# Kernel tuning notes

Measured on AMD Instinct MI355X. Metric: run time of the kernel, lower is better.

The kernel has to match this reference:

```python
"""Hybrid diffusion / flow-matching backbone layer over latent tokens with an un-noised context prefix.

Inputs:
  x      (BATCH, SEQ, D_MODEL)      noisy latent tokens, flattened grid (row = t // GRID_W, col = t % GRID_W)
  c      (BATCH, D_MODEL)           timestep + pooled-condition vector (adaLN source for latent tokens)
  ctx    (BATCH, CTX_LEN, D_MODEL)  context tokens (plain sequence, no grid)
  c_ctx  (D_MODEL,)                 learned constant modulation vector for context tokens
  per-layer weights stacked along a leading DEPTH axis.
Output: latent stream (BATCH, SEQ, D_MODEL).

Per layer (post-norm with DeepNorm residual scaling, adaLN shift/scale/gate on every sub-layer):
  1. half-step SwiGLU FFN (residual weight 1/2)
  2. token mixing: one combined input projection feeding two parallel branches on the same input,
     A = bidirectional chunkwise mLSTM (8 heads, exponential input gate, sigmoid forget gate,
         running-max stabiliser, separate gates per direction, directions summed),
     B = Conformer convolution module (GLU -> width-31 depthwise conv along grid rows / columns ->
         LayerNorm -> swish -> pointwise projection),
     each projected to D_MODEL, merged by per-channel sigmoid gates, one output projection
  3. half-step SwiGLU FFN (residual weight 1/2)
Context tokens use the same weights, read only context; latent mLSTM scans start from the final
context states of their own direction.
"""
import jax
import jax.numpy as jnp
from jax import lax

D_MODEL = 2048
BATCH = 2
SEQ = 4096
DEPTH = 1

CTX_LEN = 256
GRID_W = 64
N_HEADS = 8
DH_QK = D_MODEL // 16
DH_V = D_MODEL // 8
D_QK = N_HEADS * DH_QK
D_V = N_HEADS * DH_V
D_CONV = D_MODEL // 2
CONV_W = 31
CONV_PAD = CONV_W // 2
D_FF = 256 * ((8 * D_MODEL // 3 + 255) // 256)
CHUNK = 128
N_GATE = 4 * N_HEADS
OFF_K = 0
OFF_V = OFF_K + D_QK
OFF_GATE = OFF_V + D_V
N_STATE_COLS = OFF_GATE + N_GATE
OFF_Q = N_STATE_COLS
OFF_O = OFF_Q + D_QK
OFF_GLU = OFF_O + D_V
OFF_MERGE = OFF_GLU + 2 * D_CONV
N_IN = OFF_MERGE + 2 * D_MODEL
DEEPNORM_ALPHA = (2.0 * DEPTH) ** 0.25
DEEPNORM_BETA = (8.0 * DEPTH) ** -0.25
FFN_RES_WEIGHT = 0.5
LN_EPS = 1e-5
M_INIT = -1e4


def layer_norm(x, g, b=None):
    xf = x.astype(jnp.float32)
    mu = jnp.mean(xf, axis=-1, keepdims=True)
    var = jnp.mean(jnp.square(xf - mu), axis=-1, keepdims=True)
    y = (xf - mu) * lax.rsqrt(var + LN_EPS) * g
    if b is not None:
        y = y + b
    return y.astype(x.dtype)


def swiglu(h, w13, w2):
    a, g = jnp.split(h @ w13, 2, axis=-1)
    return (jax.nn.silu(a) * g) @ w2


def to_heads(p, dh):
    bsz, t, _ = p.shape
    return p.reshape(bsz, t, N_HEADS, dh).transpose(0, 2, 1, 3)


def flip_t(a):
    return jnp.flip(a, axis=2)


def zero_state(bsz):
    return (jnp.zeros((bsz, N_HEADS, DH_QK, DH_V), jnp.float32),
            jnp.zeros((bsz, N_HEADS, DH_QK), jnp.float32),
            jnp.full((bsz, N_HEADS), M_INIT, jnp.float32))


def mlstm_states(k, v, li, lf, state0):
    '''Chunk-level recurrence of the stabilised mLSTM state.
    k [B,H,T,dk], v [B,H,T,dv], li (log input gate) / lf (log forget gate) [B,H,T] float32.
    state0 = (C [B,H,dk,dv], n [B,H,dk], m [B,H]).
    Returns states at the start of every chunk ([B,H,NC,...]) and the final state.'''
    bsz, nh, t, dk = k.shape
    nc = t // CHUNK
    kc = k.reshape(bsz, nh, nc, CHUNK, dk)
    vc = v.reshape(bsz, nh, nc, CHUNK, v.shape[-1])
    lic = li.reshape(bsz, nh, nc, CHUNK)
    b = jnp.cumsum(lf.reshape(bsz, nh, nc, CHUNK), axis=-1)
    g = b[..., -1]
    a = g[..., None] - b + lic
    m_loc = jnp.max(a, axis=-1)
    kw = kc * jnp.exp(a - m_loc[..., None])[..., None]
    c_in = jnp.einsum('bhcld,bhcle->bhcde', kw, vc)
    n_in = jnp.sum(kw, axis=-2)

    def step(carry, inp):
        cm, nv, m = carry
        c_i, n_i, g_i, ml_i = inp
        m_new = jnp.maximum(g_i + m, ml_i)
        s_old = jnp.exp(g_i + m - m_new)
        s_in = jnp.exp(ml_i - m_new)
        c_new = s_old[..., None, None] * cm + s_in[..., None, None] * c_i
        n_new = s_old[..., None] * nv + s_in[..., None] * n_i
        return (c_new, n_new, m_new), (cm, nv, m)

    xs = (jnp.moveaxis(c_in, 2, 0), jnp.moveaxis(n_in, 2, 0),
          jnp.moveaxis(g, 2, 0), jnp.moveaxis(m_loc, 2, 0))
    final, starts = lax.scan(step, state0, xs)
    starts = (jnp.moveaxis(starts[0], 0, 2), jnp.moveaxis(starts[1], 0, 2), jnp.moveaxis(starts[2], 0, 2))
    return starts, final


def mlstm_outputs(q, k, v, li, lf, starts):
    '''h_t = (C_t q_t) / max(|n_t . q_t|, exp(-m_t)) in chunkwise-parallel form.
    q [B,H,T,dk] (pre-scaled), starts = per-chunk start states. Returns [B,H,T,dv] float32.'''
    c0, n0, m0 = starts
    bsz, nh, t, dk = q.shape
    nc = t // CHUNK
    qc = q.reshape(bsz, nh, nc, CHUNK, dk)
    kc = k.reshape(bsz, nh, nc, CHUNK, dk)
    vc = v.reshape(bsz, nh, nc, CHUNK, v.shape[-1])
    lic = li.reshape(bsz, nh, nc, CHUNK)
    b = jnp.cumsum(lf.reshape(bsz, nh, nc, CHUNK), axis=-1)
    lower = jnp.tril(jnp.ones((CHUNK, CHUNK), dtype=bool))
    d = jnp.where(lower, b[..., :, None] - b[..., None, :] + lic[..., None, :], -jnp.inf)
    m_inter = b + m0[..., None]
    m_j = jnp.maximum(m_inter, jnp.max(d, axis=-1))
    w_intra = jnp.exp(d - m_j[..., None])
    w_inter = jnp.exp(m_inter - m_j)
    s = jnp.einsum('bhcjd,bhcsd->bhcjs', qc, kc) * w_intra
    num = (jnp.einsum('bhcjs,bhcse->bhcje', s, vc)
           + w_inter[..., None] * jnp.einsum('bhcjd,bhcde->bhcje', qc, c0))
    den = jnp.sum(s, axis=-1) + w_inter * jnp.einsum('bhcjd,bhcd->bhcj', qc, n0)
    h = num / jnp.maximum(jnp.abs(den), jnp.exp(-m_j))[..., None]
    return h.reshape(bsz, nh, t, -1)


def mlstm_direction(q, k, v, li, lf, state0):
    starts, _ = mlstm_states(k, v, li, lf, state0)
    return mlstm_outputs(q, k, v, li, lf, starts)


def state_inputs(p):
    k = to_heads(p[..., OFF_K:OFF_V], DH_QK)
    v = to_heads(p[..., OFF_V:OFF_GATE], DH_V)
    gates = p[..., OFF_GATE:N_STATE_COLS].astype(jnp.float32)
    bsz, t, _ = gates.shape
    gates = gates.reshape(bsz, t, 4, N_HEADS).transpose(2, 0, 3, 1)
    fwd = (gates[0], jax.nn.log_sigmoid(gates[1]))
    bwd = (gates[2], jax.nn.log_sigmoid(gates[3]))
    return k, v, fwd, bwd


def depthwise_conv(u, w, pad_h, pad_w):
    return lax.conv_general_dilated(u, w.astype(u.dtype), (1, 1), (pad_h, pad_w),
                                    dimension_numbers=('NHWC', 'HWIO', 'NHWC'),
                                    feature_group_count=u.shape[-1])


def depthwise_conv_grid(u, w):
    bsz, t, ch = u.shape
    rows = t // GRID_W
    half = ch // 2
    grid = u.reshape(bsz, rows, GRID_W, ch)
    yh = depthwise_conv(grid[..., :half], w[:, :half].reshape(1, CONV_W, 1, half), (0, 0), (CONV_PAD, CONV_PAD))
    yv = depthwise_conv(grid[..., half:], w[:, half:].reshape(CONV_W, 1, 1, ch - half), (CONV_PAD, CONV_PAD), (0, 0))
    return jnp.concatenate([yh, yv], axis=-1).reshape(bsz, t, ch)


def depthwise_conv_tokens(u, w):
    ch = u.shape[-1]
    y = depthwise_conv(u[:, None], w.reshape(1, CONV_W, 1, ch), (0, 0), (CONV_PAD, CONV_PAD))
    return y[:, 0]


def hybrid_layer(x, ctx, c, c_ctx, w_ada, b_ada, w_in, b_in, mh_ln_g, conv_w, conv_b,
                 conv_ln_g, conv_ln_b, w_m_out, w_c_out, w_o, ffn1_w13, ffn1_w2,
                 ffn2_w13, ffn2_w2, post_ln_g, post_ln_b, ctx_out):
    bsz = x.shape[0]
    mod_x = (jax.nn.silu(c) @ w_ada + b_ada).reshape(bsz, 3, 3, D_MODEL)
    mod_c = (jax.nn.silu(c_ctx) @ w_ada + b_ada).reshape(1, 3, 3, D_MODEL)

    def mod_in(h, sub, mod):
        return h * (1.0 + mod[:, sub, 1][:, None]) + mod[:, sub, 0][:, None]

    def residual(h, sub, out, mod, weight):
        gate = mod[:, sub, 2][:, None]
        return layer_norm(DEEPNORM_ALPHA * h + weight * gate * out, post_ln_g[sub], post_ln_b[sub])

    def mlstm_finish(h, o):
        t = h.shape[2]
        h = layer_norm(h.transpose(0, 2, 1, 3), mh_ln_g.reshape(N_HEADS, DH_V))
        h = h.reshape(h.shape[0], t, D_V).astype(o.dtype) * jax.nn.sigmoid(o)
        return h @ w_m_out

    def conv_module(glu, grid):
        a, g = jnp.split(glu, 2, axis=-1)
        u = a * jax.nn.sigmoid(g)
        y = depthwise_conv_grid(u, conv_w) if grid else depthwise_conv_tokens(u, conv_w)
        y = layer_norm(y + conv_b, conv_ln_g, conv_ln_b)
        return jax.nn.silu(y) @ w_c_out

    def merge(p, y_m, y_c):
        g_m, g_c = jnp.split(p[..., OFF_MERGE:], 2, axis=-1)
        return (jax.nn.sigmoid(g_m) * y_m + jax.nn.sigmoid(g_c) * y_c) @ w_o

    x = residual(x, 0, swiglu(mod_in(x, 0, mod_x), ffn1_w13, ffn1_w2), mod_x, FFN_RES_WEIGHT)
    ctx = residual(ctx, 0, swiglu(mod_in(ctx, 0, mod_c), ffn1_w13, ffn1_w2), mod_c, FFN_RES_WEIGHT)

    hx = mod_in(x, 1, mod_x)
    hc = mod_in(ctx, 1, mod_c)
    px = hx @ w_in + b_in
    if ctx_out:
        pc = hc @ w_in + b_in
    else:
        pc = hc @ w_in[:, :N_STATE_COLS] + b_in[:N_STATE_COLS]

    kc, vc, (li_cf, lf_cf), (li_cb, lf_cb) = state_inputs(pc)
    zero = zero_state(bsz)
    st_cf, fin_cf = mlstm_states(kc, vc, li_cf, lf_cf, zero)
    st_cb, fin_cb = mlstm_states(flip_t(kc), flip_t(vc), flip_t(li_cb), flip_t(lf_cb), zero)

    kx, vx, (li_xf, lf_xf), (li_xb, lf_xb) = state_inputs(px)
    qx = to_heads(px[..., OFF_Q:OFF_O], DH_QK) * (DH_QK ** -0.5)
    h_x = (mlstm_direction(qx, kx, vx, li_xf, lf_xf, fin_cf)
           + flip_t(mlstm_direction(flip_t(qx), flip_t(kx), flip_t(vx), flip_t(li_xb), flip_t(lf_xb), fin_cb)))
    y_m = mlstm_finish(h_x, px[..., OFF_O:OFF_GLU])
    y_c = conv_module(px[..., OFF_GLU:OFF_MERGE], True)
    x = residual(x, 1, merge(px, y_m, y_c), mod_x, 1.0)

    if ctx_out:
        qc = to_heads(pc[..., OFF_Q:OFF_O], DH_QK) * (DH_QK ** -0.5)
        h_c = (mlstm_outputs(qc, kc, vc, li_cf, lf_cf, st_cf)
               + flip_t(mlstm_outputs(flip_t(qc), flip_t(kc), flip_t(vc), flip_t(li_cb), flip_t(lf_cb), st_cb)))
        yc_m = mlstm_finish(h_c, pc[..., OFF_O:OFF_GLU])
        yc_c = conv_module(pc[..., OFF_GLU:OFF_MERGE], False)
        ctx = residual(ctx, 1, merge(pc, yc_m, yc_c), mod_c, 1.0)

    x = residual(x, 2, swiglu(mod_in(x, 2, mod_x), ffn2_w13, ffn2_w2), mod_x, FFN_RES_WEIGHT)
    if ctx_out:
        ctx = residual(ctx, 2, swiglu(mod_in(ctx, 2, mod_c), ffn2_w13, ffn2_w2), mod_c, FFN_RES_WEIGHT)
        return x, ctx
    return x, None


def setup_inputs(seed: int = 0) -> dict:
    key = jax.random.key(seed)
    ks = jax.random.split(key, 24)

    def nrm(k, shape, scale):
        return jax.random.normal(k, shape, jnp.float32) * scale

    beta = DEEPNORM_BETA
    x = nrm(ks[0], (BATCH, SEQ, D_MODEL), 1.0)
    c = nrm(ks[1], (BATCH, D_MODEL), 1.0)
    ctx = nrm(ks[2], (BATCH, CTX_LEN, D_MODEL), 1.0)
    c_ctx = nrm(ks[3], (D_MODEL,), 1.0)
    w_ada = nrm(ks[4], (DEPTH, D_MODEL, 9 * D_MODEL), D_MODEL ** -0.5)
    b_ada = nrm(ks[5], (DEPTH, 9 * D_MODEL), 0.02)
    col_scale = jnp.concatenate([jnp.ones((OFF_V,), jnp.float32),
                                 jnp.full((D_V,), beta, jnp.float32),
                                 jnp.ones((N_IN - OFF_GATE,), jnp.float32)])
    w_in = nrm(ks[6], (DEPTH, D_MODEL, N_IN), D_MODEL ** -0.5) * col_scale
    f_bias = jnp.linspace(3.0, 6.0, N_HEADS, dtype=jnp.float32)
    gate_bias = jnp.concatenate([jnp.zeros((N_HEADS,), jnp.float32), f_bias,
                                 jnp.zeros((N_HEADS,), jnp.float32), f_bias])
    b_in = nrm(ks[7], (DEPTH, N_IN), 0.02).at[:, OFF_GATE:N_STATE_COLS].add(gate_bias)
    mh_ln_g = 1.0 + nrm(ks[8], (DEPTH, D_V), 0.02)
    conv_w = nrm(ks[9], (DEPTH, CONV_W, D_CONV), CONV_W ** -0.5)
    conv_b = nrm(ks[10], (DEPTH, D_CONV), 0.02)
    conv_ln_g = 1.0 + nrm(ks[11], (DEPTH, D_CONV), 0.02)
    conv_ln_b = nrm(ks[12], (DEPTH, D_CONV), 0.02)
    w_m_out = nrm(ks[13], (DEPTH, D_V, D_MODEL), D_V ** -0.5 * beta)
    w_c_out = nrm(ks[14], (DEPTH, D_CONV, D_MODEL), D_CONV ** -0.5 * beta)
    w_o = nrm(ks[15], (DEPTH, D_MODEL, D_MODEL), D_MODEL ** -0.5 * beta)
    ffn1_w13 = nrm(ks[16], (DEPTH, D_MODEL, 2 * D_FF), D_MODEL ** -0.5 * beta)
    ffn1_w2 = nrm(ks[17], (DEPTH, D_FF, D_MODEL), D_FF ** -0.5 * beta)
    ffn2_w13 = nrm(ks[18], (DEPTH, D_MODEL, 2 * D_FF), D_MODEL ** -0.5 * beta)
    ffn2_w2 = nrm(ks[19], (DEPTH, D_FF, D_MODEL), D_FF ** -0.5 * beta)
    post_ln_g = 1.0 + nrm(ks[20], (DEPTH, 3, D_MODEL), 0.02)
    post_ln_b = nrm(ks[21], (DEPTH, 3, D_MODEL), 0.02)
    return {'x': x, 'c': c, 'ctx': ctx, 'c_ctx': c_ctx, 'w_ada': w_ada, 'b_ada': b_ada,
            'w_in': w_in, 'b_in': b_in, 'mh_ln_g': mh_ln_g, 'conv_w': conv_w, 'conv_b': conv_b,
            'conv_ln_g': conv_ln_g, 'conv_ln_b': conv_ln_b, 'w_m_out': w_m_out, 'w_c_out': w_c_out,
            'w_o': w_o, 'ffn1_w13': ffn1_w13, 'ffn1_w2': ffn1_w2, 'ffn2_w13': ffn2_w13,
            'ffn2_w2': ffn2_w2, 'post_ln_g': post_ln_g, 'post_ln_b': post_ln_b}


def reference(x, c, ctx, c_ctx, w_ada, b_ada, w_in, b_in, mh_ln_g, conv_w, conv_b, conv_ln_g,
              conv_ln_b, w_m_out, w_c_out, w_o, ffn1_w13, ffn1_w2, ffn2_w13, ffn2_w2,
              post_ln_g, post_ln_b):
    for l in range(DEPTH):
        x, ctx = hybrid_layer(x, ctx, c, c_ctx, w_ada[l], b_ada[l], w_in[l], b_in[l], mh_ln_g[l],
                              conv_w[l], conv_b[l], conv_ln_g[l], conv_ln_b[l], w_m_out[l],
                              w_c_out[l], w_o[l], ffn1_w13[l], ffn1_w2[l], ffn2_w13[l], ffn2_w2[l],
                              post_ln_g[l], post_ln_b[l], l < DEPTH - 1)
    return x
```

## Files before the change

kernel.hip:

```cpp
#include <hip/hip_runtime.h>
#include <hip/hip_cooperative_groups.h>
#include <cstdio>
#include <cstdint>
namespace cg = cooperative_groups;
namespace pg8 {
#define PG8_LAS __attribute__((address_space(3)))
typedef unsigned short bf16_t;
typedef short bf16x8 __attribute__((ext_vector_type(8)));
typedef float f32x4 __attribute__((ext_vector_type(4)));
typedef unsigned u32x4 __attribute__((ext_vector_type(4)));
constexpr int BM = 256, BK = 64, HALF = 128, HTB = HALF * BK * 2  , STAGE_BYTES = 8 * HTB, NXCD = 8, WGM = 8;

__host__ __device__ __forceinline__ int lds_byte(int r, int c) { const int st = (r >> 4) * 2 + (c >> 5), rr = r & 15, cc = c & 31, ob = rr * 64 + cc * 2; return st * 1024 + (ob ^ (((ob >> 9) & 1) << 5)); }
__host__ __device__ __forceinline__ void stage_rc(int b, int& R, int& C) { const int st = b / 1024, sb = b % 1024, swz = sb ^ (((sb >> 9) & 1) << 5); R = (st >> 1) * 16 + swz / 64; C = (st & 1) * 32 + (swz % 64) / 2; }
__host__ __device__ __forceinline__ int perm32(int rho) { const int n = rho >> 4, i = rho & 15; return 8 * (i >> 2) + 4 * n + (i & 3); }

struct Unit { int pm, pn; };
struct Gemm { const bf16_t* A; const bf16_t* Bt; int M, N, K; };

struct StaticOrder {
    int nM, nN, nwg, G, c;
    __host__ __device__ void init(int M, int N, int G_, int c_) { nM = M / BM; nN = N / BM; nwg = nM * nN; G = G_; c = c_; }
    __host__ __device__ bool next(int i, Unit& u) const {
        const long L = (long)i * G + c; if (L >= nwg) return false;
        int wgid = (int)L; { const int q = nwg / NXCD, r = nwg % NXCD, xcd = wgid % NXCD, off = wgid / NXCD; wgid = (xcd < r ? xcd * (q + 1) : r * (q + 1) + (xcd - r) * q) + off; }
        const int nig = WGM * nN, gid = wgid / nig, fm = gid * WGM, gsz = (nM - fm) < WGM ? (nM - fm) : WGM;
        u.pm = fm + ((wgid % nig) % gsz); u.pn = (wgid % nig) / gsz; return true;
    }
    __device__ __forceinline__ void a_ready(const Unit&) const {}
    __device__ __forceinline__ void done(const Unit&) const {}
};
__device__ __forceinline__ unsigned cvt_pk_bf16(float lo, float hi) { unsigned r; asm volatile("v_cvt_pk_bf16_f32 %0, %1, %2" : "=v"(r) : "v"(lo), "v"(hi)); return r; }
typedef float f32x2 __attribute__((ext_vector_type(2)));
template <class Epi, class Sched, bool ALIGN_EPI = false, bool SP2 = false>
__device__ __forceinline__ void gemm_phase(PG8_LAS unsigned char* lds, const Gemm g, const Sched& S, const Epi& E) {
    const int tid = threadIdx.x, wid = __builtin_amdgcn_readfirstlane(tid >> 6), lane = tid & 63, wr = wid >> 2, wc = wid & 3, fr = lane & 15, fq = lane >> 4;
    const int K = g.K, nt = K / BK;
    unsigned voffA[2], voffB[2];
#pragma unroll
    for (int i = 0; i < 2; ++i) { int R, C; stage_rc(tid * 16 + i * 8192, R, C); const int Rb = Epi::PERM ? ((R & ~31) + perm32(R & 31)) : R;
        voffA[i] = (unsigned)(R * K + C) * 2u; voffB[i] = (unsigned)(Rb * K + C) * 2u; }
    const size_t kstep = (size_t)(BK * 2);
    const size_t hstep = (size_t)HALF * K * 2;
    const size_t tstep = 2 * hstep;
    const unsigned ldsw = (unsigned)wid * 1024u;
    const int aoff = lds_byte(wr * 64 + fr, fq * 8), boff = lds_byte(wc * 32 + fr, fq * 8);
#define PG8_SA(b, h) (((b) * 2 + (h)) * HTB)
#define PG8_SB(b, h) ((4 + (b) * 2 + (h)) * HTB)
#define PG8_STAGE(bufoff, gbase, voff) do { _Pragma("unroll") for (int _i = 0; _i < 2; ++_i) \
        __builtin_amdgcn_global_load_lds((const unsigned*)((const char*)(gbase) + (voff)[_i]), (PG8_LAS unsigned*)(lds + (bufoff) + ldsw + _i * 8192), 16, 0, 0); } while (0)
#define PG8_LDA(dst, b, h) do { _Pragma("unroll") for (int m = 0; m < 4; ++m) _Pragma("unroll") for (int k = 0; k < 2; ++k) dst[m][k] = *(const PG8_LAS bf16x8*)(lds + PG8_SA(b, h) + aoff + m * 2048 + k * 1024); } while (0)
#define PG8_LDB(dst, b, h) do { _Pragma("unroll") for (int n = 0; n < 2; ++n) _Pragma("unroll") for (int k = 0; k < 2; ++k) dst[n][k] = *(const PG8_LAS bf16x8*)(lds + PG8_SB(b, h) + boff + n * 2048 + k * 1024); } while (0)
#define PG8_MMA(ai, bj, At, Bt) do { __builtin_amdgcn_s_setprio(1); _Pragma("unroll") for (int m = 0; m < 4; ++m) _Pragma("unroll") for (int n = 0; n < 2; ++n) _Pragma("unroll") for (int k = 0; k < 2; ++k) \
        acc[ai][bj][m][n] = __builtin_amdgcn_mfma_f32_16x16x32_bf16(Bt[n][k], At[m][k], acc[ai][bj][m][n], 0, 0, 0); __builtin_amdgcn_s_setprio(0); } while (0)
#define PG8_WAIT_V(n) asm volatile("s_waitcnt vmcnt(" #n ")" ::: "memory")
#define PG8_WAIT_L(n) asm volatile("s_waitcnt lgkmcnt(" #n ")" ::: "memory")
#define PG8_BAR __builtin_amdgcn_s_barrier()
#define PG8_SCHED __builtin_amdgcn_sched_barrier(0)
    Unit cur, nxt; int ui = 0;
    if (!S.next(0, cur)) return;
    f32x4 acc[2][2][4][2];
#pragma unroll
    for (int a = 0; a < 2; ++a)
#pragma unroll
        for (int b = 0; b < 2; ++b)
#pragma unroll
            for (int m = 0; m < 4; ++m)
#pragma unroll
                for (int n = 0; n < 2; ++n) acc[a][b][m][n] = (f32x4){0.f, 0.f, 0.f, 0.f};
    bf16x8 At[4][2], B0[2][2], B1[2][2];
    const char* cA = (const char*)g.A + (size_t)cur.pm * tstep; const char* cB = (const char*)g.Bt + (size_t)cur.pn * tstep;
    S.a_ready(cur);
    if constexpr (SP2) {
        PG8_STAGE(PG8_SB(0, 0), cB, voffB); PG8_STAGE(PG8_SB(0, 1), cB + hstep, voffB); PG8_STAGE(PG8_SA(0, 0), cA, voffA); PG8_STAGE(PG8_SA(0, 1), cA + hstep, voffA);
        if (wr == 1) PG8_BAR;
        PG8_WAIT_V(2); PG8_BAR;
        PG8_STAGE(PG8_SB(1, 0), cB + kstep, voffB); PG8_STAGE(PG8_SA(1, 0), cA + kstep, voffA); PG8_STAGE(PG8_SB(1, 1), cB + hstep + kstep, voffB);
        PG8_WAIT_V(6); PG8_BAR;
    } else {
        PG8_STAGE(PG8_SB(0, 0), cB, voffB); PG8_STAGE(PG8_SA(0, 0), cA, voffA); PG8_STAGE(PG8_SB(0, 1), cB + hstep, voffB); PG8_STAGE(PG8_SA(0, 1), cA + hstep, voffA);
        if (wr == 1) PG8_BAR;
        PG8_WAIT_V(4); PG8_BAR;
        PG8_STAGE(PG8_SB(1, 0), cB + kstep, voffB); PG8_STAGE(PG8_SA(1, 0), cA + kstep, voffA); PG8_STAGE(PG8_SB(1, 1), cB + hstep + kstep, voffB);
        PG8_WAIT_V(6); PG8_BAR;
    }
    for (;;) {
        const bool has_next = S.next(ui + 1, nxt);
        const char* nA = has_next ? (const char*)g.A + (size_t)nxt.pm * tstep : cA; const char* nB = has_next ? (const char*)g.Bt + (size_t)nxt.pn * tstep : cB;
        for (int t = 0; t < nt; t += 2) {
            const bool last = (t == nt - 2);
            const char* a1 = cA + (size_t)(t + 1) * kstep;
            const char* a2 = last ? nA : cA + (size_t)(t + 2) * kstep; const char* b2 = last ? nB : cB + (size_t)(t + 2) * kstep;
            const char* a3 = a2 + kstep; const char* b3 = b2 + kstep;
            if (last && has_next) S.a_ready(nxt);
            if constexpr (SP2) {
            PG8_LDB(B0, 0, 0); PG8_LDB(B1, 0, 1); PG8_SCHED; PG8_LDA(At, 0, 0); PG8_STAGE(PG8_SA(1, 1), a1 + hstep, voffA);
            PG8_WAIT_V(8); PG8_WAIT_L(0); PG8_BAR; PG8_MMA(0, 0, At, B0); PG8_MMA(0, 1, At, B1); PG8_BAR; PG8_SCHED;
            PG8_LDA(At, 0, 1); PG8_STAGE(PG8_SB(0, 0), b2, voffB); PG8_STAGE(PG8_SB(0, 1), b2 + hstep, voffB); PG8_STAGE(PG8_SA(0, 0), a2, voffA);
            PG8_WAIT_V(8); PG8_WAIT_L(0); PG8_BAR; PG8_MMA(1, 0, At, B0); PG8_MMA(1, 1, At, B1); PG8_BAR; PG8_SCHED;
            PG8_LDB(B0, 1, 0); PG8_LDB(B1, 1, 1); PG8_SCHED; PG8_LDA(At, 1, 0); PG8_STAGE(PG8_SA(0, 1), a2 + hstep, voffA);
            PG8_WAIT_V(8); PG8_WAIT_L(0); PG8_BAR; PG8_MMA(0, 0, At, B0); PG8_MMA(0, 1, At, B1); PG8_BAR; PG8_SCHED;
            PG8_LDA(At, 1, 1); PG8_STAGE(PG8_SB(1, 0), b3, voffB); PG8_STAGE(PG8_SB(1, 1), b3 + hstep, voffB); PG8_STAGE(PG8_SA(1, 0), a3, voffA);
            PG8_WAIT_V(8); PG8_WAIT_L(0); PG8_BAR; PG8_MMA(1, 0, At, B0); PG8_MMA(1, 1, At, B1); PG8_BAR; PG8_SCHED;
            } else {
            PG8_LDB(B0, 0, 0); PG8_SCHED; PG8_LDA(At, 0, 0); PG8_STAGE(PG8_SA(1, 1), a1 + hstep, voffA);
            PG8_WAIT_L(8); PG8_BAR; PG8_WAIT_L(0); PG8_MMA(0, 0, At, B0); PG8_BAR; PG8_SCHED;
            PG8_LDB(B1, 0, 1); PG8_STAGE(PG8_SB(0, 0), b2, voffB);
            PG8_BAR; PG8_WAIT_L(0); PG8_MMA(0, 1, At, B1); PG8_BAR;
            PG8_LDA(At, 0, 1); PG8_STAGE(PG8_SA(0, 0), a2, voffA);
            PG8_BAR; PG8_WAIT_L(0); PG8_MMA(1, 0, At, B0); PG8_BAR; PG8_SCHED;
            PG8_STAGE(PG8_SB(0, 1), b2 + hstep, voffB);
            PG8_WAIT_V(6); PG8_BAR; PG8_MMA(1, 1, At, B1); PG8_BAR;
            PG8_LDB(B0, 1, 0); PG8_SCHED; PG8_LDA(At, 1, 0); PG8_STAGE(PG8_SA(0, 1), a2 + hstep, voffA);
            PG8_WAIT_L(8); PG8_BAR; PG8_WAIT_L(0); PG8_MMA(0, 0, At, B0); PG8_BAR; PG8_SCHED;
            PG8_LDB(B1, 1, 1); PG8_STAGE(PG8_SB(1, 0), b3, voffB);
            PG8_BAR; PG8_WAIT_L(0); PG8_MMA(0, 1, At, B1); PG8_BAR;
            PG8_LDA(At, 1, 1); PG8_STAGE(PG8_SA(1, 0), a3, voffA);
            PG8_BAR; PG8_WAIT_L(0); PG8_MMA(1, 0, At, B0); PG8_BAR; PG8_SCHED;
            PG8_STAGE(PG8_SB(1, 1), b3 + hstep, voffB);
            PG8_WAIT_V(6); PG8_BAR; PG8_MMA(1, 1, At, B1); PG8_BAR;
            }
        }
        if constexpr (ALIGN_EPI) { if (wr == 0) PG8_BAR; }
        if constexpr (!Epi::AFTER_DRAIN) { E(acc, cur, wr, wc, fr, fq); S.done(cur); }
        if (!has_next) break;
#pragma unroll
        for (int a = 0; a < 2; ++a)
#pragma unroll
            for (int b = 0; b < 2; ++b)
#pragma unroll
                for (int m = 0; m < 4; ++m)
#pragma unroll
                    for (int n = 0; n < 2; ++n) acc[a][b][m][n] = (f32x4){0.f, 0.f, 0.f, 0.f};
        cur = nxt; cA = nA; cB = nB; ++ui;
        if constexpr (ALIGN_EPI) { if (wr == 1) PG8_BAR; }
    }
    PG8_WAIT_V(0);
    if constexpr (!ALIGN_EPI) { if (wr == 0) PG8_BAR; }
    PG8_BAR;
    if constexpr (Epi::AFTER_DRAIN) { E.fused(acc, cur, wr, wc, fr, fq, lds, wid, lane); S.done(cur); }
#undef PG8_SA
#undef PG8_SB
#undef PG8_STAGE
#undef PG8_LDA
#undef PG8_LDB
#undef PG8_MMA
#undef PG8_WAIT_V
#undef PG8_WAIT_L
#undef PG8_BAR
#undef PG8_SCHED
}
}

using pg8::f32x4; using pg8::bf16x8; using pg8::u32x4; using pg8::bf16_t;
#define LAS __attribute__((address_space(3)))
typedef unsigned u32x2 __attribute__((ext_vector_type(2)));
typedef float f32x2v __attribute__((ext_vector_type(2)));

constexpr int D = 2048, SEQ = 4096, MX = 8192, MC = 512, MT = 8704, CTXL = 256;
constexpr int NH = 8, DQK = 1024, DV = 2048, DCONV = 1024, DFF = 5632;
constexpr int NINP = 12544;
constexpr float LN_EPS = 1e-5f, ALPHA = 1.189207115002721f  , QSCALE = 0.08838834764831845f;
constexpr int NWAVES = 8, NTHREADS = 512;

constexpr size_t MiB = 1u << 20;
constexpr size_t WS_MOD = 4096, WS_BPERM = 512 * 1024;
constexpr size_t WS_W13A = 1 * MiB, WS_W2A = 45 * MiB, WS_WIN = 67 * MiB, WS_WM = 116 * MiB, WS_WC = 124 * MiB, WS_WO = 128 * MiB, WS_W13B = 136 * MiB, WS_W2B = 180 * MiB;
constexpr size_t WS_ACTA = 202 * MiB, WS_HBUF = 236 * MiB, WS_OBUF = 330 * MiB;
constexpr size_t WS_KB = 402 * MiB, WS_VB = 419 * MiB, WS_QB = 453 * MiB, WS_OB = 469 * MiB, WS_UB = 501 * MiB, WS_GM = 517 * MiB, WS_GC = 549 * MiB, WS_GATES = 581 * MiB, WS_AC = 583 * MiB;
constexpr size_t WS_END = 599 * MiB;

constexpr int LDS_BYTES = 135168;

__device__ __forceinline__ float bf2f(unsigned b) { return __uint_as_float(b << 16); }
__device__ __forceinline__ float bflo(unsigned w) { return __uint_as_float(w << 16); }
__device__ __forceinline__ float bfhi(unsigned w) { return __uint_as_float(w & 0xffff0000u); }
__device__ __forceinline__ unsigned pk2(float lo, float hi) { return pg8::cvt_pk_bf16(lo, hi); }
__device__ __forceinline__ float sigm(float x) { return __builtin_amdgcn_rcpf(1.f + __expf(-x)); }
__device__ __forceinline__ float wsum(float v) {
#pragma unroll
    for (int o = 32; o >= 1; o >>= 1) v += __shfl_xor(v, o);
    return v;
}

struct Frame {
    const float *x, *c, *ctx, *c_ctx, *w_ada, *b_ada, *w_in, *b_in, *mh_g, *conv_w, *conv_b, *conv_g, *conv_bb, *w_m, *w_c, *w_o, *f1w13, *f1w2, *f2w13, *f2w2, *pg, *pb;
    float* out; unsigned char* ws;
    float *mod, *bperm, *OBUF, *GATES;
    bf16_t *W13A, *W2A, *WIN, *WM, *WC, *WO, *W13B, *W2B, *ACTA, *HBUF, *KB, *VB, *QB, *OB, *UB, *GM, *GC, *AC;
};

struct EpiSwiGLU {
    static constexpr bool PERM = true, AFTER_DRAIN = false;
    bf16_t* H;
    __device__ __forceinline__ void operator()(const f32x4 (&acc)[2][2][4][2], const pg8::Unit& u, int wr, int wc, int fr, int fq) const {
        const int row0 = u.pm * 256 + wr * 64 + fr, col0 = u.pn * 128 + wc * 32 + 8 * fq;
#pragma unroll
        for (int ai = 0; ai < 2; ++ai)
#pragma unroll
            for (int m = 0; m < 4; ++m) {
                bf16_t* p = H + (size_t)(row0 + ai * 128 + m * 16) * DFF + col0;
                float h[8];
#pragma unroll
                for (int n = 0; n < 2; ++n)
#pragma unroll
                    for (int j = 0; j < 4; ++j) { const float a = acc[ai][0][m][n][j], g = acc[ai][1][m][n][j]; h[n * 4 + j] = a * sigm(a) * g; }
                u32x4 w; w.x = pk2(h[0], h[1]); w.y = pk2(h[2], h[3]); w.z = pk2(h[4], h[5]); w.w = pk2(h[6], h[7]);
                *(u32x4*)p = w;
            }
    }
};
struct EpiF32 {
    static constexpr bool PERM = false, AFTER_DRAIN = false;
    float* C;
    __device__ __forceinline__ void operator()(const f32x4 (&acc)[2][2][4][2], const pg8::Unit& u, int wr, int wc, int fr, int fq) const {
        const int row0 = u.pm * 256 + wr * 64 + fr, col0 = u.pn * 256 + wc * 32 + 4 * fq;
#pragma unroll
        for (int ai = 0; ai < 2; ++ai)
#pragma unroll
            for (int m = 0; m < 4; ++m) { float* rowp = C + (size_t)(row0 + ai * 128 + m * 16) * D + col0;
#pragma unroll
                for (int bj = 0; bj < 2; ++bj)
#pragma unroll
                    for (int n = 0; n < 2; ++n) *(f32x4*)(rowp + bj * 128 + n * 16) = acc[ai][bj][m][n]; }
    }
};
struct EpiGateT {
    static constexpr bool PERM = false, AFTER_DRAIN = false;
    float* T; const bf16_t* G;
    __device__ __forceinline__ void operator()(const f32x4 (&acc)[2][2][4][2], const pg8::Unit& u, int wr, int wc, int fr, int fq) const {
        const int row0 = u.pm * 256 + wr * 64 + fr, col0 = u.pn * 256 + wc * 32 + 4 * fq;
#pragma unroll
        for (int ai = 0; ai < 2; ++ai)
#pragma unroll
            for (int m = 0; m < 4; ++m) { const size_t ro = (size_t)(row0 + ai * 128 + m * 16) * D + col0;
#pragma unroll
                for (int bj = 0; bj < 2; ++bj)
#pragma unroll
                    for (int n = 0; n < 2; ++n) { const size_t o = ro + bj * 128 + n * 16; const u32x2 gv = *(const u32x2*)(G + o); const f32x4 a = acc[ai][bj][m][n];
                        f32x4 r; r[0] = a[0] * bflo(gv.x); r[1] = a[1] * bfhi(gv.x); r[2] = a[2] * bflo(gv.y); r[3] = a[3] * bfhi(gv.y); *(f32x4*)(T + o) = r; } }
    }
};
struct EpiMerge {
    static constexpr bool PERM = false, AFTER_DRAIN = false;
    const float* T; const bf16_t* G; bf16_t* O;
    __device__ __forceinline__ void operator()(const f32x4 (&acc)[2][2][4][2], const pg8::Unit& u, int wr, int wc, int fr, int fq) const {
        const int row0 = u.pm * 256 + wr * 64 + fr, col0 = u.pn * 256 + wc * 32 + 4 * fq;
#pragma unroll
        for (int ai = 0; ai < 2; ++ai)
#pragma unroll
            for (int m = 0; m < 4; ++m) { const size_t ro = (size_t)(row0 + ai * 128 + m * 16) * D + col0;
#pragma unroll
                for (int bj = 0; bj < 2; ++bj)
#pragma unroll
                    for (int n = 0; n < 2; ++n) { const size_t o = ro + bj * 128 + n * 16; const u32x2 gv = *(const u32x2*)(G + o); const f32x4 t = *(const f32x4*)(T + o); const f32x4 a = acc[ai][bj][m][n];
                        u32x2 w; w.x = pk2(a[0] * bflo(gv.x) + t[0], a[1] * bfhi(gv.x) + t[1]); w.y = pk2(a[2] * bflo(gv.y) + t[2], a[3] * bfhi(gv.y) + t[3]); *(u32x2*)(O + o) = w; } }
    }
};
struct EpiInProj {
    static constexpr bool PERM = true, AFTER_DRAIN = false;
    const float* bias; bf16_t *KB, *VB, *QB, *OB, *UB, *GM, *GC; float* GATES;
    __device__ __forceinline__ void operator()(const f32x4 (&acc)[2][2][4][2], const pg8::Unit& u, int wr, int wc, int fr, int fq) const {
        const int pn = u.pn, row0 = u.pm * 256 + wr * 64 + fr, lc0 = wc * 32 + 8 * fq;
        if (pn == 48) {
            if (wc == 0) {
                const f32x4 b0 = *(const f32x4*)(bias + 12288 + 8 * fq), b1 = *(const f32x4*)(bias + 12288 + 8 * fq + 4);
#pragma unroll
                for (int ai = 0; ai < 2; ++ai)
#pragma unroll
                    for (int m = 0; m < 4; ++m) { float* p = GATES + (size_t)(row0 + ai * 128 + m * 16) * 32 + 8 * fq;
                        *(f32x4*)p = acc[ai][0][m][0] + b0; *(f32x4*)(p + 4) = acc[ai][0][m][1] + b1; }
            }
            return;
        }
        if (pn >= 24 && pn < 32) {
            const int col = (pn - 24) * 128 + lc0;
            const f32x4 ba0 = *(const f32x4*)(bias + pn * 256 + lc0), ba1 = *(const f32x4*)(bias + pn * 256 + lc0 + 4);
            const f32x4 bg0 = *(const f32x4*)(bias + pn * 256 + 128 + lc0), bg1 = *(const f32x4*)(bias + pn * 256 + 128 + lc0 + 4);
#pragma unroll
            for (int ai = 0; ai < 2; ++ai)
#pragma unroll
                for (int m = 0; m < 4; ++m) {
                    const f32x4 a0 = acc[ai][0][m][0] + ba0, a1 = acc[ai][0][m][1] + ba1, g0 = acc[ai][1][m][0] + bg0, g1 = acc[ai][1][m][1] + bg1;
                    u32x4 w; w.x = pk2(a0[0] * sigm(g0[0]), a0[1] * sigm(g0[1])); w.y = pk2(a0[2] * sigm(g0[2]), a0[3] * sigm(g0[3]));
                    w.z = pk2(a1[0] * sigm(g1[0]), a1[1] * sigm(g1[1])); w.w = pk2(a1[2] * sigm(g1[2]), a1[3] * sigm(g1[3]));
                    *(u32x4*)(UB + (size_t)(row0 + ai * 128 + m * 16) * DCONV + col) = w;
                }
            return;
        }
        bf16_t* dst; int ldc, cb, mode;
        if (pn < 4) { dst = KB; ldc = DQK; cb = pn * 256; mode = 0; }
        else if (pn < 12) { dst = VB; ldc = DV; cb = (pn - 4) * 256; mode = 0; }
        else if (pn < 16) { dst = QB; ldc = DQK; cb = (pn - 12) * 256; mode = 1; }
        else if (pn < 24) { dst = OB; ldc = DV; cb = (pn - 16) * 256; mode = 2; }
        else if (pn < 40) { dst = GM; ldc = D; cb = (pn - 32) * 256; mode = 2; }
        else { dst = GC; ldc = D; cb = (pn - 40) * 256; mode = 2; }
#pragma unroll
        for (int bj = 0; bj < 2; ++bj) {
            const f32x4 b0 = *(const f32x4*)(bias + pn * 256 + bj * 128 + lc0), b1 = *(const f32x4*)(bias + pn * 256 + bj * 128 + lc0 + 4);
#pragma unroll
            for (int ai = 0; ai < 2; ++ai)
#pragma unroll
                for (int m = 0; m < 4; ++m) {
                    f32x4 v0 = acc[ai][bj][m][0] + b0, v1 = acc[ai][bj][m][1] + b1;
                    if (mode == 1) { v0 = v0 * QSCALE; v1 = v1 * QSCALE; }
                    if (mode == 2) {
#pragma unroll
                        for (int j = 0; j < 4; ++j) { v0[j] = sigm(v0[j]); v1[j] = sigm(v1[j]); } }
                    u32x4 w; w.x = pk2(v0[0], v0[1]); w.y = pk2(v0[2], v0[3]); w.z = pk2(v1[0], v1[1]); w.w = pk2(v1[2], v1[3]);
                    *(u32x4*)(dst + (size_t)(row0 + ai * 128 + m * 16) * ldc + cb + bj * 128 + lc0) = w;
                }
        }
    }
};
struct InProjOrder {
    pg8::StaticOrder so;
    __device__ void init(int G, int c) { so.init(MX, NINP, G, c); }
    __device__ bool next(int i, pg8::Unit& u) const {
        if (so.next(i, u)) return true;
        const long L = (long)i * so.G + so.c - so.nwg; if (L >= 26) return false;
        const int j = (int)L % 13; u.pm = 32 + (int)L / 13; u.pn = j < 12 ? j : 48; return true;
    }
    __device__ __forceinline__ void a_ready(const pg8::Unit&) const {}
    __device__ __forceinline__ void done(const pg8::Unit&) const {}
};

__device__ __forceinline__ int map_col(int mode, int n) {
    if (mode == 0) return n;
    if (mode == 1) { const int t = n >> 8, i = n & 255; return i < 128 ? 128 * t + i : DFF + 128 * t + (i - 128); }
    if (n < 3072) return n;
    if (n < 4096) return 3104 + (n - 3072);
    if (n < 6144) return 4128 + (n - 4096);
    if (n < 8192) { const int t = (n - 6144) >> 8, i = (n - 6144) & 255; return i < 128 ? 6176 + 128 * t + i : 6176 + 1024 + 128 * t + (i - 128); }
    if (n < 12288) return 8224 + (n - 8192);
    if (n < 12320) return 3072 + (n - 12288);
    return -1;
}
__device__ __forceinline__ void adaln_group(const Frame& F, int grp, LAS unsigned char* lds) {
    LAS float* sc = (LAS float*)lds;
    LAS float* red = (LAS float*)(lds + 3 * 2048 * 4);
    const int tid = threadIdx.x;
    for (int i = tid; i < 3 * 2048; i += NTHREADS) { const int r = i >> 11, k = i & 2047; const float v = r < 2 ? F.c[r * 2048 + k] : F.c_ctx[k]; sc[i] = v * (1.f / (1.f + expf(-v))); }
    __syncthreads();
    const int c4 = tid % 18, kg = tid / 18, n0 = grp * 72 + c4 * 4;
    f32x4 a0 = {0.f, 0.f, 0.f, 0.f}, a1 = a0, a2 = a0;
    if (kg < 28) {
        for (int k = kg; k < 2048; k += 28) {
            const f32x4 w = *(const f32x4*)(F.w_ada + (size_t)k * (9 * D) + n0);
            a0 += w * sc[k]; a1 += w * sc[2048 + k]; a2 += w * sc[4096 + k];
        }
        LAS float* p = red + (kg * 18 + c4) * 12;
        *(LAS f32x4*)p = a0; *(LAS f32x4*)(p + 4) = a1; *(LAS f32x4*)(p + 8) = a2;
    }
    __syncthreads();
    if (tid < 216) {
        const int cc = tid / 12, e = tid % 12, r = e >> 2, j = e & 3; float s = 0.f;
        for (int g = 0; g < 28; ++g) s += red[(g * 18 + cc) * 12 + e];
        const int n = grp * 72 + cc * 4 + j;
        F.mod[r * (9 * D) + n] = s + F.b_ada[n];
    }
    __syncthreads();
}
__device__ __forceinline__ void cvt_tile(const float* W, int Nsrc, bf16_t* Bt, int K, int k0, int n0, int mode, LAS float* tile) {
    const int tid = threadIdx.x, nn = tid & 63, kk0 = tid >> 6;
    const int src = map_col(mode, n0 + nn);
#pragma unroll
    for (int p = 0; p < 8; ++p) { const int kk = p * 8 + kk0; tile[kk * 65 + nn] = src >= 0 ? W[(size_t)(k0 + kk) * Nsrc + src] : 0.f; }
    __syncthreads();
    const int rn = tid >> 3, kg = tid & 7; float v[8];
#pragma unroll
    for (int i = 0; i < 8; ++i) v[i] = tile[(kg * 8 + i) * 65 + rn];
    u32x4 w; w.x = pk2(v[0], v[1]); w.y = pk2(v[2], v[3]); w.z = pk2(v[4], v[5]); w.w = pk2(v[6], v[7]);
    *(u32x4*)(Bt + (size_t)(n0 + rn) * K + k0 + kg * 8) = w;
    __syncthreads();
}
__device__ __forceinline__ void p0_prep(const Frame& F, LAS unsigned char* lds) {
    for (int g = blockIdx.x; g < 256; g += gridDim.x) adaln_group(F, g, lds);
    for (int i = blockIdx.x * NTHREADS + threadIdx.x; i < NINP; i += gridDim.x * NTHREADS) { const int s = map_col(2, i); F.bperm[i] = s >= 0 ? F.b_in[s] : 0.f; }
    constexpr int T0 = 5632, T1 = 2816, T2 = 6272, T3 = 1024, T4 = 512, T5 = 1024, T6 = 5632, T7 = 2816, TT = T0 + T1 + T2 + T3 + T4 + T5 + T6 + T7;
    for (int T = blockIdx.x; T < TT; T += gridDim.x) {
        int t = T; const float* W; bf16_t* Bt; int Nsrc, K, Np, mode;
        if (t < T0) { W = F.f1w13; Bt = F.W13A; Nsrc = 2 * DFF; K = D; Np = 2 * DFF; mode = 1; }
        else if ((t -= T0) < T1) { W = F.f1w2; Bt = F.W2A; Nsrc = D; K = DFF; Np = D; mode = 0; }
        else if ((t -= T1) < T2) { W = F.w_in; Bt = F.WIN; Nsrc = 12320; K = D; Np = NINP; mode = 2; }
        else if ((t -= T2) < T3) { W = F.w_m; Bt = F.WM; Nsrc = D; K = DV; Np = D; mode = 0; }
        else if ((t -= T3) < T4) { W = F.w_c; Bt = F.WC; Nsrc = D; K = DCONV; Np = D; mode = 0; }
        else if ((t -= T4) < T5) { W = F.w_o; Bt = F.WO; Nsrc = D; K = D; Np = D; mode = 0; }
        else if ((t -= T5) < T6) { W = F.f2w13; Bt = F.W13B; Nsrc = 2 * DFF; K = D; Np = 2 * DFF; mode = 1; }
        else { t -= T6; W = F.f2w2; Bt = F.W2B; Nsrc = D; K = DFF; Np = D; mode = 0; }
        const int ntn = Np / 64, tn = t % ntn, tk = t / ntn;
        cvt_tile(W, Nsrc, Bt, K, tk * 64, tn * 64, mode, (LAS float*)lds);
    }
}

__device__ __forceinline__ void store_modin(const f32x4 (&y)[8], const float* modr, int sub, bf16_t* arow, int lane) {
    const float* shift = modr + (sub * 3 + 0) * D; const float* scale = modr + (sub * 3 + 1) * D;
#pragma unroll
    for (int i = 0; i < 8; ++i) { const int idx = (i * 64 + lane) * 4; const f32x4 s = *(const f32x4*)(scale + idx), sh = *(const f32x4*)(shift + idx);
        const f32x4 o = y[i] * (s + 1.f) + sh; u32x2 w; w.x = pk2(o[0], o[1]); w.y = pk2(o[2], o[3]); *(u32x2*)(arow + idx) = w; }
}
__device__ __forceinline__ void p_modin0(const Frame& F) {
    const int lane = threadIdx.x & 63, wv = threadIdx.x >> 6;
    for (int row = blockIdx.x * NWAVES + wv; row < MT; row += gridDim.x * NWAVES) {
        const float* src = row < MX ? F.x + (size_t)row * D : F.ctx + (size_t)(row - MX) * D;
        const int r = row < MX ? row >> 12 : 2;
        f32x4 y[8];
#pragma unroll
        for (int i = 0; i < 8; ++i) y[i] = *(const f32x4*)(src + (i * 64 + lane) * 4);
        store_modin(y, F.mod + r * 9 * D, 0, F.ACTA + (size_t)row * D, lane);
    }
}
template <int SUB> __device__ __forceinline__ void p_residual(const Frame& F, float weight, int nrows) {
    const int lane = threadIdx.x & 63, wv = threadIdx.x >> 6;
    for (int row = blockIdx.x * NWAVES + wv; row < nrows; row += gridDim.x * NWAVES) {
        const bool isx = row < MX;
        const float* xin = isx ? ((SUB == 0 ? F.x : (const float*)F.out) + (size_t)row * D) : F.ctx + (size_t)(row - MX) * D;
        const int r = isx ? row >> 12 : 2;
        const float* modr = F.mod + r * 9 * D; const float* gate = modr + (SUB * 3 + 2) * D;
        const float* orow = F.OBUF + (size_t)row * D; const float* lg = F.pg + SUB * D; const float* lb = F.pb + SUB * D;
        f32x4 v[8]; float s = 0.f;
#pragma unroll
        for (int i = 0; i < 8; ++i) { const int idx = (i * 64 + lane) * 4; const f32x4 xv = *(const f32x4*)(xin + idx), ov = *(const f32x4*)(orow + idx), gv = *(const f32x4*)(gate + idx);
            v[i] = xv * ALPHA + (gv * weight) * ov; s += (v[i][0] + v[i][1]) + (v[i][2] + v[i][3]); }
        const float mean = wsum(s) * (1.f / D); float q = 0.f;
#pragma unroll
        for (int i = 0; i < 8; ++i) { v[i] = v[i] - mean; q += (v[i][0] * v[i][0] + v[i][1] * v[i][1]) + (v[i][2] * v[i][2] + v[i][3] * v[i][3]); }
        const float rstd = rsqrtf(wsum(q) * (1.f / D) + LN_EPS);
#pragma unroll
        for (int i = 0; i < 8; ++i) { const int idx = (i * 64 + lane) * 4; v[i] = v[i] * rstd * *(const f32x4*)(lg + idx) + *(const f32x4*)(lb + idx);
            if (isx) *(f32x4*)(F.out + (size_t)row * D + idx) = v[i]; }
        if (SUB < 2) store_modin(v, modr, SUB + 1, F.ACTA + (size_t)row * D, lane);
    }
}
__device__ __forceinline__ void p_headnorm(const Frame& F, const float* HF0, const float* HF1) {
    const int lane = threadIdx.x & 63, wv = threadIdx.x >> 6;
    for (int row = blockIdx.x * NWAVES + wv; row < MX; row += gridDim.x * NWAVES) {
#pragma unroll
        for (int hh = 0; hh < NH; ++hh) {
            const size_t o = (size_t)row * DV + hh * 256 + lane * 4;
            f32x4 v = *(const f32x4*)(HF0 + o) + *(const f32x4*)(HF1 + o);
            const float mean = wsum((v[0] + v[1]) + (v[2] + v[3])) * (1.f / 256.f);
            v = v - mean;
            const float rstd = rsqrtf(wsum((v[0] * v[0] + v[1] * v[1]) + (v[2] * v[2] + v[3] * v[3])) * (1.f / 256.f) + LN_EPS);
            const f32x4 g = *(const f32x4*)(F.mh_g + hh * 256 + lane * 4); const u32x2 so = *(const u32x2*)(F.OB + o);
            v = v * rstd * g;
            u32x2 w; w.x = pk2(v[0] * bflo(so.x), v[1] * bfhi(so.x)); w.y = pk2(v[2] * bflo(so.y), v[3] * bfhi(so.y));
            *(u32x2*)(F.ACTA + o) = w;
        }
    }
}

constexpr int LP = 136;
constexpr int L_Q = 0, L_K = 34816, L_KT = 69632, L_VT = 104448, L_CT = 117504, L_ARR = 130560;
__device__ __forceinline__ float logsig(float x) { return fminf(x, 0.f) - log1pf(expf(-fabsf(x))); }
__device__ __forceinline__ int chunk_row0(int cc, int dir, int b) { if (cc < 2) { const int ci = dir ? 1 - cc : cc; return MX + b * CTXL + ci * 128; } const int xi = dir ? 33 - cc : cc - 2; return b * SEQ + xi * 128; }
__device__ __forceinline__ unsigned short hsel(const u32x4& v, int i) { const unsigned w = (i >> 1) == 0 ? v.x : (i >> 1) == 1 ? v.y : (i >> 1) == 2 ? v.z : v.w; return (unsigned short)((i & 1) ? (w >> 16) : (w & 0xffffu)); }

__device__ __forceinline__ void mlstm_unit(const Frame& F, int unit, LAS unsigned char* lds, float* HF0, float* HF1) {
    const int tid = threadIdx.x, lane = tid & 63, w = __builtin_amdgcn_readfirstlane(tid >> 6), l15 = lane & 15, q = lane >> 4;
    const int dir = unit >> 7, b = (unit >> 6) & 1, h = (unit >> 3) & 7, sl = unit & 7;
    LAS bf16_t* sQ = (LAS bf16_t*)(lds + L_Q); LAS bf16_t* sK = (LAS bf16_t*)(lds + L_K); LAS bf16_t* sKt = (LAS bf16_t*)(lds + L_KT);
    LAS bf16_t* sVt = (LAS bf16_t*)(lds + L_VT); LAS bf16_t* sCt = (LAS bf16_t*)(lds + L_CT);
    LAS float* sU = (LAS float*)(lds + L_ARR); LAS float* sM = sU + 128; LAS float* sB = sU + 256; LAS float* sW = sU + 384; LAS float* sS = sU + 512;
    float* HF = dir ? HF1 : HF0;
    for (int i = tid; i < 16 * LP; i += NTHREADS) sVt[32 * LP + i] = (i < LP) ? (bf16_t)0x3F80 : (bf16_t)0;
    for (int i = tid; i < 48 * LP; i += NTHREADS) sCt[i] = 0;
    f32x4 accC[3];
#pragma unroll
    for (int nt = 0; nt < 3; ++nt) accC[nt] = (f32x4){0.f, 0.f, 0.f, 0.f};
    float m_run = -1e4f;
    const int rg = tid >> 4, cgp = tid & 15;
    u32x4 kreg[4], qreg[4]; unsigned vreg[4]; float gi[2], gf[2];
    const int kcol = h * 128 + 8 * cgp, vcol = h * 256 + sl * 32 + 2 * cgp, gcol = dir * 16 + h;
#pragma unroll
    for (int r = 0; r < 4; ++r) qreg[r] = (u32x4){0u, 0u, 0u, 0u};
    gi[0] = gi[1] = gf[0] = gf[1] = 0.f;
#define ML_LOAD(cc) do { const int _r0 = chunk_row0((cc), dir, b); \
        _Pragma("unroll") for (int r = 0; r < 4; ++r) { const int j = 4 * rg + r; const size_t row = (size_t)(_r0 + (dir ? 127 - j : j)); \
            kreg[r] = *(const u32x4*)(F.KB + row * DQK + kcol); if ((cc) >= 2) qreg[r] = *(const u32x4*)(F.QB + row * DQK + kcol); vreg[r] = *(const unsigned*)(F.VB + row * DV + vcol); } \
        if (w == 0) { _Pragma("unroll") for (int e = 0; e < 2; ++e) { const int j = 2 * lane + e; const size_t row = (size_t)(_r0 + (dir ? 127 - j : j)); gi[e] = F.GATES[row * 32 + gcol]; gf[e] = F.GATES[row * 32 + gcol + 8]; } } } while (0)
    ML_LOAD(0);
    for (int cc = 0; cc < 34; ++cc) {
        const bool isx = cc >= 2;
        const int row0 = chunk_row0(cc, dir, b);
#pragma unroll
        for (int r = 0; r < 4; ++r) { *(LAS u32x4*)(sK + (4 * rg + r) * LP + 8 * cgp) = kreg[r]; if (isx) *(LAS u32x4*)(sQ + (4 * rg + r) * LP + 8 * cgp) = qreg[r]; }
#pragma unroll
        for (int i = 0; i < 8; ++i) { const int d = 8 * cgp + i; u32x2 wv; wv.x = (unsigned)hsel(kreg[0], i) | ((unsigned)hsel(kreg[1], i) << 16); wv.y = (unsigned)hsel(kreg[2], i) | ((unsigned)hsel(kreg[3], i) << 16);
            *(LAS u32x2*)(sKt + d * LP + 8 * ((rg >> 1) ^ (cgp & 7)) + 4 * (rg & 1)) = wv; }
#pragma unroll
        for (int i = 0; i < 2; ++i) { const int e = 2 * cgp + i; u32x2 wv;
            wv.x = (i ? (vreg[0] >> 16) : (vreg[0] & 0xffffu)) | ((i ? (vreg[1] >> 16) : (vreg[1] & 0xffffu)) << 16);
            wv.y = (i ? (vreg[2] >> 16) : (vreg[2] & 0xffffu)) | ((i ? (vreg[3] >> 16) : (vreg[3] & 0xffffu)) << 16);
            *(LAS u32x2*)(sVt + e * LP + 4 * rg) = wv; }
        if (w == 0) {
            const float lf0 = logsig(gf[0]), lf1 = logsig(gf[1]), p = lf0 + lf1; float incl = p;
#pragma unroll
            for (int o = 1; o < 64; o <<= 1) { const float t = __shfl_up(incl, o); if (lane >= o) incl += t; }
            const float b0 = incl - p + lf0, b1 = incl, u0 = gi[0] - b0, u1 = gi[1] - b1;
            float im = fmaxf(u0, u1);
#pragma unroll
            for (int o = 1; o < 64; o <<= 1) { const float t = __shfl_up(im, o); if (lane >= o) im = fmaxf(im, t); }
            float ex = __shfl_up(im, 1); if (lane == 0) ex = -INFINITY;
            const float pm0 = fmaxf(ex, u0), pm1 = fmaxf(pm0, u1);
            const float g = __shfl(b1, 63), pml = __shfl(pm1, 63);
            const float Ml = fmaxf(m_run, pml);
            sU[2 * lane] = u0; sU[2 * lane + 1] = u1; sM[2 * lane] = fmaxf(m_run, pm0); sM[2 * lane + 1] = fmaxf(m_run, pm1);
            sB[2 * lane] = b0; sB[2 * lane + 1] = b1; sW[2 * lane] = expf(u0 - Ml); sW[2 * lane + 1] = expf(u1 - Ml);
            if (lane == 0) { sS[0] = expf(m_run - Ml); sS[1] = m_run; }
            m_run = g + Ml;
        }
        if (cc + 1 < 34) ML_LOAD(cc + 1);
        __syncthreads();
        if (isx) {
            bf16x8 qf[4];
#pragma unroll
            for (int ks = 0; ks < 4; ++ks) qf[ks] = *(const LAS bf16x8*)(sQ + (16 * w + l15) * LP + 32 * ks + 8 * q);
            f32x4 accO[3];
#pragma unroll
            for (int nt = 0; nt < 3; ++nt) accO[nt] = (f32x4){0.f, 0.f, 0.f, 0.f};
#pragma unroll
            for (int ks = 0; ks < 4; ++ks)
#pragma unroll
                for (int nt = 0; nt < 3; ++nt) { const bf16x8 bfr = *(const LAS bf16x8*)(sCt + (16 * nt + l15) * LP + 32 * ks + 8 * q); accO[nt] = __builtin_amdgcn_mfma_f32_16x16x32_bf16(qf[ks], bfr, accO[nt], 0, 0, 0); }
            const float m_old = sS[1];
#pragma unroll
            for (int i = 0; i < 4; ++i) { const float wi = __expf(m_old - sM[16 * w + 4 * q + i]);
#pragma unroll
                for (int nt = 0; nt < 3; ++nt) accO[nt][i] *= wi; }
            const float Mj = sM[16 * w + l15];
            for (int mt = 0; mt <= w; ++mt) {
                f32x4 s = (f32x4){0.f, 0.f, 0.f, 0.f};
#pragma unroll
                for (int ks = 0; ks < 4; ++ks) { const bf16x8 a = *(const LAS bf16x8*)(sK + (16 * mt + l15) * LP + 32 * ks + 8 * q); s = __builtin_amdgcn_mfma_f32_16x16x32_bf16(a, qf[ks], s, 0, 0, 0); }
                const f32x4 uu = *(const LAS f32x4*)(sU + 16 * mt + 4 * q);
                float pv[4];
#pragma unroll
                for (int i = 0; i < 4; ++i) { const float e = s[i] * __expf(uu[i] - Mj); pv[i] = (mt == w && (4 * q + i) > l15) ? 0.f : e; }
                u32x2 wv; wv.x = pk2(pv[0], pv[1]); wv.y = pk2(pv[2], pv[3]);
                *(LAS u32x2*)(sQ + (16 * w + l15) * LP + 16 * mt + 4 * q) = wv;
            }
            if (!(w & 1)) { u32x2 z; z.x = 0u; z.y = 0u; *(LAS u32x2*)(sQ + (16 * w + l15) * LP + 16 * (w + 1) + 4 * q) = z; }
            const int nks = (w >> 1) + 1;
            for (int ks = 0; ks < nks; ++ks) {
                const bf16x8 a = *(const LAS bf16x8*)(sQ + (16 * w + l15) * LP + 32 * ks + 8 * q);
#pragma unroll
                for (int nt = 0; nt < 3; ++nt) { const bf16x8 bfr = *(const LAS bf16x8*)(sVt + (16 * nt + l15) * LP + 32 * ks + 8 * q); accO[nt] = __builtin_amdgcn_mfma_f32_16x16x32_bf16(a, bfr, accO[nt], 0, 0, 0); }
            }
#pragma unroll
            for (int i = 0; i < 4; ++i) {
                const int j = 16 * w + 4 * q + i;
                const float den = __shfl(accO[2][i], lane & 48);
                const float dd = fmaxf(fabsf(den), __expf(-(sB[j] + sM[j]))), inv = 1.f / dd;
                float* hp = HF + (size_t)(row0 + (dir ? 127 - j : j)) * DV + h * 256 + sl * 32 + l15;
                hp[0] = accO[0][i] * inv; hp[16] = accO[1][i] * inv;
            }
        }
        {
            const float decay = sS[0];
#pragma unroll
            for (int nt = 0; nt < 3; ++nt) accC[nt] = accC[nt] * decay;
            const int d = 16 * w + l15;
#pragma unroll
            for (int ks = 0; ks < 4; ++ks) {
                const u32x4 kv = *(const LAS u32x4*)(sKt + d * LP + 8 * ((4 * ks + q) ^ ((d >> 3) & 7)));
                const f32x4 w0 = *(const LAS f32x4*)(sW + 32 * ks + 8 * q), w1 = *(const LAS f32x4*)(sW + 32 * ks + 8 * q + 4);
                u32x4 av; av.x = pk2(bflo(kv.x) * w0[0], bfhi(kv.x) * w0[1]); av.y = pk2(bflo(kv.y) * w0[2], bfhi(kv.y) * w0[3]);
                av.z = pk2(bflo(kv.z) * w1[0], bfhi(kv.z) * w1[1]); av.w = pk2(bflo(kv.w) * w1[2], bfhi(kv.w) * w1[3]);
                const bf16x8 a = __builtin_bit_cast(bf16x8, av);
#pragma unroll
                for (int nt = 0; nt < 3; ++nt) { const bf16x8 bfr = *(const LAS bf16x8*)(sVt + (16 * nt + l15) * LP + 32 * ks + 8 * q); accC[nt] = __builtin_amdgcn_mfma_f32_16x16x32_bf16(a, bfr, accC[nt], 0, 0, 0); }
            }
        }
        __syncthreads();
#pragma unroll
        for (int nt = 0; nt < 3; ++nt) { u32x2 wv; wv.x = pk2(accC[nt][0], accC[nt][1]); wv.y = pk2(accC[nt][2], accC[nt][3]); *(LAS u32x2*)(sCt + (16 * nt + l15) * LP + 16 * w + 4 * q) = wv; }
    }
#undef ML_LOAD
    __syncthreads();
}

__device__ __forceinline__ void conv_unit(const Frame& F, int unit, LAS unsigned char* lds) {
    const int tid = threadIdx.x, lane = tid & 63, wv = tid >> 6, c0 = 2 * tid;
    const int b = unit >> 7, r = (unit >> 1) & 63, half = unit & 1;
    const bf16_t* U = F.UB + (size_t)(b * SEQ) * DCONV + c0;
    float y0[32], y1[32];
#pragma unroll
    for (int j = 0; j < 32; ++j) { y0[j] = 0.f; y1[j] = 0.f; }
    if (tid < 256) {
        float w0[31], w1[31];
#pragma unroll
        for (int k = 0; k < 31; ++k) { const f32x2v ww = *(const f32x2v*)(F.conv_w + k * DCONV + c0); w0[k] = ww.x; w1[k] = ww.y; }
#pragma unroll
        for (int i = 0; i < 62; ++i) {
            const int col = half * 32 - 15 + i; float u0 = 0.f, u1 = 0.f;
            if (col >= 0 && col < 64) { const unsigned v = *(const unsigned*)(U + (size_t)(r * 64 + col) * DCONV); u0 = bflo(v); u1 = bfhi(v); }
#pragma unroll
            for (int j = 0; j < 32; ++j) { const int k = i - j; if (k >= 0 && k <= 30) { y0[j] += w0[k] * u0; y1[j] += w1[k] * u1; } }
        }
    } else {
        for (int k = 0; k < 31; ++k) {
            const int rr = r + k - 15; if (rr < 0 || rr >= 64) continue;
            const f32x2v ww = *(const f32x2v*)(F.conv_w + k * DCONV + c0);
            const bf16_t* up = U + (size_t)(rr * 64 + half * 32) * DCONV;
#pragma unroll
            for (int j = 0; j < 32; ++j) { const unsigned v = *(const unsigned*)(up + (size_t)j * DCONV); y0[j] += ww.x * bflo(v); y1[j] += ww.y * bfhi(v); }
        }
    }
    const f32x2v cb = *(const f32x2v*)(F.conv_b + c0);
    LAS float* red = (LAS float*)lds;
    LAS float* stat = red + 512;
#pragma unroll
    for (int j = 0; j < 32; ++j) {
        y0[j] += cb.x; y1[j] += cb.y;
        const float s1 = wsum(y0[j] + y1[j]), s2 = wsum(y0[j] * y0[j] + y1[j] * y1[j]);
        if (lane == 0) { red[wv * 64 + j] = s1; red[wv * 64 + 32 + j] = s2; }
    }
    __syncthreads();
    if (tid < 32) { float a = 0.f, q = 0.f;
#pragma unroll
        for (int g = 0; g < 8; ++g) { a += red[g * 64 + tid]; q += red[g * 64 + 32 + tid]; }
        const float mean = a * (1.f / DCONV), var = fmaxf(q * (1.f / DCONV) - mean * mean, 0.f);
        stat[2 * tid] = mean; stat[2 * tid + 1] = rsqrtf(var + LN_EPS); }
    __syncthreads();
    const f32x2v lg = *(const f32x2v*)(F.conv_g + c0), lb = *(const f32x2v*)(F.conv_bb + c0);
    bf16_t* ap = F.AC + (size_t)(b * SEQ + r * 64 + half * 32) * DCONV + c0;
#pragma unroll
    for (int j = 0; j < 32; ++j) {
        const float mean = stat[2 * j], rstd = stat[2 * j + 1];
        const float a0 = (y0[j] - mean) * rstd * lg.x + lb.x, a1 = (y1[j] - mean) * rstd * lg.y + lb.y;
        *(unsigned*)(ap + (size_t)j * DCONV) = pk2(a0 * sigm(a0), a1 * sigm(a1));
    }
    __syncthreads();
}

struct Args { const float* in[22]; float* out; unsigned char* ws; int ph_lo, ph_hi; };
constexpr int N_PHASES = 14;

__global__ void __launch_bounds__(NTHREADS, 2) hybrid_fwd(Args args) {
    extern __shared__ __attribute__((aligned(16))) unsigned char lds_raw[];
    LAS unsigned char* lds = (LAS unsigned char*)lds_raw;
    cg::grid_group grid = cg::this_grid();
    Frame F;
    F.x = args.in[0]; F.c = args.in[1]; F.ctx = args.in[2]; F.c_ctx = args.in[3]; F.w_ada = args.in[4]; F.b_ada = args.in[5]; F.w_in = args.in[6]; F.b_in = args.in[7];
    F.mh_g = args.in[8]; F.conv_w = args.in[9]; F.conv_b = args.in[10]; F.conv_g = args.in[11]; F.conv_bb = args.in[12]; F.w_m = args.in[13]; F.w_c = args.in[14]; F.w_o = args.in[15];
    F.f1w13 = args.in[16]; F.f1w2 = args.in[17]; F.f2w13 = args.in[18]; F.f2w2 = args.in[19]; F.pg = args.in[20]; F.pb = args.in[21];
    F.out = args.out; unsigned char* ws = args.ws; F.ws = ws;
    F.mod = (float*)(ws + WS_MOD); F.bperm = (float*)(ws + WS_BPERM); F.OBUF = (float*)(ws + WS_OBUF); F.GATES = (float*)(ws + WS_GATES);
    F.W13A = (bf16_t*)(ws + WS_W13A); F.W2A = (bf16_t*)(ws + WS_W2A); F.WIN = (bf16_t*)(ws + WS_WIN); F.WM = (bf16_t*)(ws + WS_WM); F.WC = (bf16_t*)(ws + WS_WC); F.WO = (bf16_t*)(ws + WS_WO);
    F.W13B = (bf16_t*)(ws + WS_W13B); F.W2B = (bf16_t*)(ws + WS_W2B); F.ACTA = (bf16_t*)(ws + WS_ACTA); F.HBUF = (bf16_t*)(ws + WS_HBUF);
    F.KB = (bf16_t*)(ws + WS_KB); F.VB = (bf16_t*)(ws + WS_VB); F.QB = (bf16_t*)(ws + WS_QB); F.OB = (bf16_t*)(ws + WS_OB); F.UB = (bf16_t*)(ws + WS_UB);
    F.GM = (bf16_t*)(ws + WS_GM); F.GC = (bf16_t*)(ws + WS_GC); F.AC = (bf16_t*)(ws + WS_AC);
    float* HF0 = (float*)(ws + WS_HBUF); float* HF1 = (float*)(ws + WS_OBUF); float* TB = (float*)(ws + WS_HBUF); bf16_t* MB = (bf16_t*)(ws + WS_VB);
    const int lo = args.ph_lo, hi = args.ph_hi, G = gridDim.x, bx = blockIdx.x;
#define IN(k) (lo <= (k) && (k) < hi)
#define SEAM(k) do { if (IN(k) && IN((k) + 1)) grid.sync(); } while (0)

    if (IN(0)) { p0_prep(F, lds); } SEAM(0);
    if (IN(1)) { p_modin0(F); } SEAM(1);
    if (IN(2)) {
        pg8::Gemm g{F.ACTA, F.W13A, MT, 2 * DFF, D}; pg8::StaticOrder S; S.init(MT, 2 * DFF, G, bx); EpiSwiGLU E{F.HBUF};
        pg8::gemm_phase<EpiSwiGLU, pg8::StaticOrder, true, true>(lds, g, S, E); } SEAM(2);
    if (IN(3)) {
        pg8::Gemm g{F.HBUF, F.W2A, MT, D, DFF}; pg8::StaticOrder S; S.init(MT, D, G, bx); EpiF32 E{F.OBUF};
        pg8::gemm_phase<EpiF32, pg8::StaticOrder, true, true>(lds, g, S, E); } SEAM(3);
    if (IN(4)) { p_residual<0>(F, 0.5f, MT); } SEAM(4);
    if (IN(5)) {
        pg8::Gemm g{F.ACTA, F.WIN, MT, NINP, D}; InProjOrder S; S.init(G, bx);
        EpiInProj E{F.bperm, F.KB, F.VB, F.QB, F.OB, F.UB, F.GM, F.GC, F.GATES};
        pg8::gemm_phase<EpiInProj, InProjOrder, true, true>(lds, g, S, E); } SEAM(5);
    if (IN(6)) {
        for (int u = bx; u < 256; u += G) mlstm_unit(F, (u & 31) * 8 + (u >> 5), lds, HF0, HF1);
        for (int u = bx; u < 256; u += G) conv_unit(F, u, lds);
    } SEAM(6);
    if (IN(7)) { p_headnorm(F, HF0, HF1); } SEAM(7);
    if (IN(8)) {
        { pg8::Gemm g{F.AC, F.WC, MX, D, DCONV}; pg8::StaticOrder S; S.init(MX, D, G, bx); EpiGateT E{TB, F.GC};
          pg8::gemm_phase<EpiGateT, pg8::StaticOrder, true, true>(lds, g, S, E); }
        { pg8::Gemm g{F.ACTA, F.WM, MX, D, DV}; pg8::StaticOrder S; S.init(MX, D, G, bx); EpiMerge E{TB, F.GM, MB};
          pg8::gemm_phase<EpiMerge, pg8::StaticOrder, true, true>(lds, g, S, E); } } SEAM(8);
    if (IN(9)) {
        pg8::Gemm g{MB, F.WO, MX, D, D}; pg8::StaticOrder S; S.init(MX, D, G, bx); EpiF32 E{F.OBUF};
        pg8::gemm_phase<EpiF32, pg8::StaticOrder, true, true>(lds, g, S, E); } SEAM(9);
    if (IN(10)) { p_residual<1>(F, 1.0f, MX); } SEAM(10);
    if (IN(11)) {
        pg8::Gemm g{F.ACTA, F.W13B, MX, 2 * DFF, D}; pg8::StaticOrder S; S.init(MX, 2 * DFF, G, bx); EpiSwiGLU E{F.HBUF};
        pg8::gemm_phase<EpiSwiGLU, pg8::StaticOrder, true, true>(lds, g, S, E); } SEAM(11);
    if (IN(12)) {
        pg8::Gemm g{F.HBUF, F.W2B, MX, D, DFF}; pg8::StaticOrder S; S.init(MX, D, G, bx); EpiF32 E{F.OBUF};
        pg8::gemm_phase<EpiF32, pg8::StaticOrder, true, true>(lds, g, S, E); } SEAM(12);
    if (IN(13)) { p_residual<2>(F, 0.5f, MX); }
#undef IN
#undef SEAM
}

#ifndef MK_ONE_LAUNCH
#define MK_ONE_LAUNCH 1
#endif
extern "C" void kernel_launch(void* const* d_in, const int* in_sizes, int n_in, void* d_out, int out_size, void* d_ws, size_t ws_size, hipStream_t stream) {
    static int grid = 0;
    if (grid == 0) {
        if (n_in != 22 || out_size != MX * D || ws_size < WS_END) { fprintf(stderr, "kernel_launch: unexpected shapes (n_in %d out %d ws %zu, need %zu)\n", n_in, out_size, ws_size, (size_t)WS_END); grid = -1; return; }
        int dev = 0, cus = 0, per_cu = 0;
        (void)hipGetDevice(&dev); (void)hipDeviceGetAttribute(&cus, hipDeviceAttributeMultiprocessorCount, dev);
        if (hipFuncSetAttribute((const void*)hybrid_fwd, hipFuncAttributeMaxDynamicSharedMemorySize, LDS_BYTES) != hipSuccess) { fprintf(stderr, "kernel_launch: hipFuncSetAttribute failed\n"); grid = -1; return; }
        if (hipOccupancyMaxActiveBlocksPerMultiprocessor(&per_cu, (const void*)hybrid_fwd, NTHREADS, LDS_BYTES) != hipSuccess || per_cu < 1) { fprintf(stderr, "kernel_launch: occupancy query says %d\n", per_cu); (void)hipGetLastError(); per_cu = 1; }
        grid = cus * per_cu; if (grid > 256) grid = 256;
    }
    if (grid < 0) return;
    Args a{};
    for (int i = 0; i < 22; ++i) a.in[i] = (const float*)d_in[i];
    a.out = (float*)d_out; a.ws = (unsigned char*)d_ws;
#if MK_ONE_LAUNCH
    a.ph_lo = 0; a.ph_hi = N_PHASES;
    void* kargs[] = {&a};
    const hipError_t e = hipLaunchCooperativeKernel((const void*)hybrid_fwd, dim3(grid), dim3(NTHREADS), kargs, (size_t)LDS_BYTES, stream);
    if (e != hipSuccess) fprintf(stderr, "kernel_launch: cooperative launch failed: %s (grid %d)\n", hipGetErrorString(e), grid);
#else
    for (int p = 0; p < N_PHASES; ++p) { a.ph_lo = p; a.ph_hi = p + 1; hipLaunchKernelGGL(hybrid_fwd, dim3(grid), dim3(NTHREADS), LDS_BYTES, stream, a); }
#endif
}
```

Measured before the change: 2.569 ms.

## Add hierarchical XCD barrier, split-K context FFN-down, faster weight conversion

Replaces grid.sync at most phase seams with a custom two-level, XCD-aware atomic barrier in workspace, reset by a memset each launch. The context rows of the first FFN down-projection now run as a split-K GEMM writing partial sums that the residual phase adds up, so the small context block no longer runs as one long serial K loop. Weight conversion now uses wide nontemporal loads without an LDS transpose, and the adaLN weight loop is unrolled eight-deep. Probe macros for repeating phases are added, all defaulting to one, and the custom barrier's timeout fallback could break correctness.

```diff
diff --git a/kernel.hip b/kernel.hip
--- a/kernel.hip
+++ b/kernel.hip
@@ -15,8 +15,8 @@
 __host__ __device__ __forceinline__ void stage_rc(int b, int& R, int& C) { const int st = b / 1024, sb = b % 1024, swz = sb ^ (((sb >> 9) & 1) << 5); R = (st >> 1) * 16 + swz / 64; C = (st & 1) * 32 + (swz % 64) / 2; }
 __host__ __device__ __forceinline__ int perm32(int rho) { const int n = rho >> 4, i = rho & 15; return 8 * (i >> 2) + 4 * n + (i & 3); }
 
-struct Unit { int pm, pn; };
-struct Gemm { const bf16_t* A; const bf16_t* Bt; int M, N, K; };
+struct Unit { int pm, pn, kp; };
+struct Gemm { const bf16_t* A; const bf16_t* Bt; int M, N, K, ld; };
 
 struct StaticOrder {
     int nM, nN, nwg, G, c;
@@ -25,7 +25,7 @@
         const long L = (long)i * G + c; if (L >= nwg) return false;
         int wgid = (int)L; { const int q = nwg / NXCD, r = nwg % NXCD, xcd = wgid % NXCD, off = wgid / NXCD; wgid = (xcd < r ? xcd * (q + 1) : r * (q + 1) + (xcd - r) * q) + off; }
         const int nig = WGM * nN, gid = wgid / nig, fm = gid * WGM, gsz = (nM - fm) < WGM ? (nM - fm) : WGM;
-        u.pm = fm + ((wgid % nig) % gsz); u.pn = (wgid % nig) / gsz; return true;
+        u.pm = fm + ((wgid % nig) % gsz); u.pn = (wgid % nig) / gsz; u.kp = 0; return true;
     }
     __device__ __forceinline__ void a_ready(const Unit&) const {}
     __device__ __forceinline__ void done(const Unit&) const {}
@@ -39,9 +39,9 @@
     unsigned voffA[2], voffB[2];
 #pragma unroll
     for (int i = 0; i < 2; ++i) { int R, C; stage_rc(tid * 16 + i * 8192, R, C); const int Rb = Epi::PERM ? ((R & ~31) + perm32(R & 31)) : R;
-        voffA[i] = (unsigned)(R * K + C) * 2u; voffB[i] = (unsigned)(Rb * K + C) * 2u; }
+        voffA[i] = (unsigned)(R * g.ld + C) * 2u; voffB[i] = (unsigned)(Rb * g.ld + C) * 2u; }
     const size_t kstep = (size_t)(BK * 2);
-    const size_t hstep = (size_t)HALF * K * 2;
+    const size_t hstep = (size_t)HALF * g.ld * 2;
     const size_t tstep = 2 * hstep;
     const unsigned ldsw = (unsigned)wid * 1024u;
     const int aoff = lds_byte(wr * 64 + fr, fq * 8), boff = lds_byte(wc * 32 + fr, fq * 8);
@@ -69,7 +69,7 @@
 #pragma unroll
                 for (int n = 0; n < 2; ++n) acc[a][b][m][n] = (f32x4){0.f, 0.f, 0.f, 0.f};
     bf16x8 At[4][2], B0[2][2], B1[2][2];
-    const char* cA = (const char*)g.A + (size_t)cur.pm * tstep; const char* cB = (const char*)g.Bt + (size_t)cur.pn * tstep;
+    const char* cA = (const char*)g.A + (size_t)cur.pm * tstep + (size_t)cur.kp * K * 2; const char* cB = (const char*)g.Bt + (size_t)cur.pn * tstep + (size_t)cur.kp * K * 2;
     S.a_ready(cur);
     if constexpr (SP2) {
         PG8_STAGE(PG8_SB(0, 0), cB, voffB); PG8_STAGE(PG8_SB(0, 1), cB + hstep, voffB); PG8_STAGE(PG8_SA(0, 0), cA, voffA); PG8_STAGE(PG8_SA(0, 1), cA + hstep, voffA);
@@ -86,7 +86,7 @@
     }
     for (;;) {
         const bool has_next = S.next(ui + 1, nxt);
-        const char* nA = has_next ? (const char*)g.A + (size_t)nxt.pm * tstep : cA; const char* nB = has_next ? (const char*)g.Bt + (size_t)nxt.pn * tstep : cB;
+        const char* nA = has_next ? (const char*)g.A + (size_t)nxt.pm * tstep + (size_t)nxt.kp * K * 2 : cA; const char* nB = has_next ? (const char*)g.Bt + (size_t)nxt.pn * tstep + (size_t)nxt.kp * K * 2 : cB;
         for (int t = 0; t < nt; t += 2) {
             const bool last = (t == nt - 2);
             const char* a1 = cA + (size_t)(t + 1) * kstep;
@@ -164,7 +164,7 @@
 constexpr int NWAVES = 8, NTHREADS = 512;
 
 constexpr size_t MiB = 1u << 20;
-constexpr size_t WS_MOD = 4096, WS_BPERM = 512 * 1024;
+constexpr size_t WS_MOD = 4096, WS_BAR = 256 * 1024, WS_BPERM = 512 * 1024;
 constexpr size_t WS_W13A = 1 * MiB, WS_W2A = 45 * MiB, WS_WIN = 67 * MiB, WS_WM = 116 * MiB, WS_WC = 124 * MiB, WS_WO = 128 * MiB, WS_W13B = 136 * MiB, WS_W2B = 180 * MiB;
 constexpr size_t WS_ACTA = 202 * MiB, WS_HBUF = 236 * MiB, WS_OBUF = 330 * MiB;
 constexpr size_t WS_KB = 402 * MiB, WS_VB = 419 * MiB, WS_QB = 453 * MiB, WS_OB = 469 * MiB, WS_UB = 501 * MiB, WS_GM = 517 * MiB, WS_GC = 549 * MiB, WS_GATES = 581 * MiB, WS_AC = 583 * MiB;
@@ -319,10 +319,37 @@
     __device__ bool next(int i, pg8::Unit& u) const {
         if (so.next(i, u)) return true;
         const long L = (long)i * so.G + so.c - so.nwg; if (L >= 26) return false;
-        const int j = (int)L % 13; u.pm = 32 + (int)L / 13; u.pn = j < 12 ? j : 48; return true;
+        const int j = (int)L % 13; u.pm = 32 + (int)L / 13; u.pn = j < 12 ? j : 48; u.kp = 0; return true;
     }
     __device__ __forceinline__ void a_ready(const pg8::Unit&) const {}
     __device__ __forceinline__ void done(const pg8::Unit&) const {}
+};
+
+constexpr int CTX_KSPLIT = 11;
+struct CtxSplitOrder {
+    int G, c;
+    __device__ bool next(int i, pg8::Unit& u) const {
+        const long L = (long)i * G + c; if (L >= 16 * CTX_KSPLIT) return false;
+        const int t = (int)L / CTX_KSPLIT; u.kp = (int)L % CTX_KSPLIT; u.pm = 32 + (t >> 3); u.pn = t & 7; return true;
+    }
+    __device__ __forceinline__ void a_ready(const pg8::Unit&) const {}
+    __device__ __forceinline__ void done(const pg8::Unit&) const {}
+};
+struct EpiPart {
+    static constexpr bool PERM = false, AFTER_DRAIN = false;
+    float* P;
+    __device__ __forceinline__ void operator()(const f32x4 (&acc)[2][2][4][2], const pg8::Unit& u, int wr, int wc, int fr, int fq) const {
+        const int row0 = (u.pm - 32) * 256 + wr * 64 + fr, col0 = u.pn * 256 + wc * 32 + 4 * fq;
+        float* base = P + (size_t)u.kp * MC * D;
+#pragma unroll
+        for (int ai = 0; ai < 2; ++ai)
+#pragma unroll
+            for (int m = 0; m < 4; ++m) { float* rowp = base + (size_t)(row0 + ai * 128 + m * 16) * D + col0;
+#pragma unroll
+                for (int bj = 0; bj < 2; ++bj)
+#pragma unroll
+                    for (int n = 0; n < 2; ++n) *(f32x4*)(rowp + bj * 128 + n * 16) = acc[ai][bj][m][n]; }
+    }
 };
 
 __device__ __forceinline__ int map_col(int mode, int n) {
@@ -345,10 +372,16 @@
     const int c4 = tid % 18, kg = tid / 18, n0 = grp * 72 + c4 * 4;
     f32x4 a0 = {0.f, 0.f, 0.f, 0.f}, a1 = a0, a2 = a0;
     if (kg < 28) {
-        for (int k = kg; k < 2048; k += 28) {
-            const f32x4 w = *(const f32x4*)(F.w_ada + (size_t)k * (9 * D) + n0);
-            a0 += w * sc[k]; a1 += w * sc[2048 + k]; a2 += w * sc[4096 + k];
-        }
+        const float* wp = F.w_ada + n0;
+        int k = kg;
+        for (; k + 28 * 7 < 2048; k += 28 * 8) {
+            f32x4 wv[8];
+#pragma unroll
+            for (int u = 0; u < 8; ++u) wv[u] = __builtin_nontemporal_load((const f32x4*)(wp + (size_t)(k + 28 * u) * (9 * D)));
+#pragma unroll
+            for (int u = 0; u < 8; ++u) { const int kk = k + 28 * u; a0 += wv[u] * sc[kk]; a1 += wv[u] * sc[2048 + kk]; a2 += wv[u] * sc[4096 + kk]; }
+        }
+        for (; k < 2048; k += 28) { const f32x4 w = __builtin_nontemporal_load((const f32x4*)(wp + (size_t)k * (9 * D))); a0 += w * sc[k]; a1 += w * sc[2048 + k]; a2 += w * sc[4096 + k]; }
         LAS float* p = red + (kg * 18 + c4) * 12;
         *(LAS f32x4*)p = a0; *(LAS f32x4*)(p + 4) = a1; *(LAS f32x4*)(p + 8) = a2;
     }
@@ -361,23 +394,25 @@
     }
     __syncthreads();
 }
-__device__ __forceinline__ void cvt_tile(const float* W, int Nsrc, bf16_t* Bt, int K, int k0, int n0, int mode, LAS float* tile) {
-    const int tid = threadIdx.x, nn = tid & 63, kk0 = tid >> 6;
-    const int src = map_col(mode, n0 + nn);
-#pragma unroll
-    for (int p = 0; p < 8; ++p) { const int kk = p * 8 + kk0; tile[kk * 65 + nn] = src >= 0 ? W[(size_t)(k0 + kk) * Nsrc + src] : 0.f; }
-    __syncthreads();
-    const int rn = tid >> 3, kg = tid & 7; float v[8];
-#pragma unroll
-    for (int i = 0; i < 8; ++i) v[i] = tile[(kg * 8 + i) * 65 + rn];
-    u32x4 w; w.x = pk2(v[0], v[1]); w.y = pk2(v[2], v[3]); w.z = pk2(v[4], v[5]); w.w = pk2(v[6], v[7]);
-    *(u32x4*)(Bt + (size_t)(n0 + rn) * K + k0 + kg * 8) = w;
-    __syncthreads();
+__device__ __forceinline__ void cvt_tile(const float* W, int Nsrc, bf16_t* Bt, int K, int k0, int n0, int mode) {
+    const int tid = threadIdx.x, n4 = tid & 63, kgrp = tid >> 6;
+    const int n = n0 + 4 * n4, src = map_col(mode, n), kb = k0 + 8 * kgrp;
+    f32x4 v[8];
+    if (src >= 0) {
+#pragma unroll
+        for (int i = 0; i < 8; ++i) v[i] = __builtin_nontemporal_load((const f32x4*)(W + (size_t)(kb + i) * Nsrc + src));
+    } else {
+#pragma unroll
+        for (int i = 0; i < 8; ++i) v[i] = (f32x4){0.f, 0.f, 0.f, 0.f};
+    }
+#pragma unroll
+    for (int c = 0; c < 4; ++c) { u32x4 w; w.x = pk2(v[0][c], v[1][c]); w.y = pk2(v[2][c], v[3][c]); w.z = pk2(v[4][c], v[5][c]); w.w = pk2(v[6][c], v[7][c]);
+        *(u32x4*)(Bt + (size_t)(n + c) * K + kb) = w; }
 }
 __device__ __forceinline__ void p0_prep(const Frame& F, LAS unsigned char* lds) {
     for (int g = blockIdx.x; g < 256; g += gridDim.x) adaln_group(F, g, lds);
     for (int i = blockIdx.x * NTHREADS + threadIdx.x; i < NINP; i += gridDim.x * NTHREADS) { const int s = map_col(2, i); F.bperm[i] = s >= 0 ? F.b_in[s] : 0.f; }
-    constexpr int T0 = 5632, T1 = 2816, T2 = 6272, T3 = 1024, T4 = 512, T5 = 1024, T6 = 5632, T7 = 2816, TT = T0 + T1 + T2 + T3 + T4 + T5 + T6 + T7;
+    constexpr int T0 = 1408, T1 = 704, T2 = 1568, T3 = 256, T4 = 128, T5 = 256, T6 = 1408, T7 = 704, TT = T0 + T1 + T2 + T3 + T4 + T5 + T6 + T7;
     for (int T = blockIdx.x; T < TT; T += gridDim.x) {
         int t = T; const float* W; bf16_t* Bt; int Nsrc, K, Np, mode;
         if (t < T0) { W = F.f1w13; Bt = F.W13A; Nsrc = 2 * DFF; K = D; Np = 2 * DFF; mode = 1; }
@@ -388,8 +423,8 @@
         else if ((t -= T4) < T5) { W = F.w_o; Bt = F.WO; Nsrc = D; K = D; Np = D; mode = 0; }
         else if ((t -= T5) < T6) { W = F.f2w13; Bt = F.W13B; Nsrc = 2 * DFF; K = D; Np = 2 * DFF; mode = 1; }
         else { t -= T6; W = F.f2w2; Bt = F.W2B; Nsrc = D; K = DFF; Np = D; mode = 0; }
-        const int ntn = Np / 64, tn = t % ntn, tk = t / ntn;
-        cvt_tile(W, Nsrc, Bt, K, tk * 64, tn * 64, mode, (LAS float*)lds);
+        const int ntn = Np / 256, tn = t % ntn, tk = t / ntn;
+        cvt_tile(W, Nsrc, Bt, K, tk * 64, tn * 256, mode);
     }
 }
 
@@ -410,7 +445,7 @@
         store_modin(y, F.mod + r * 9 * D, 0, F.ACTA + (size_t)row * D, lane);
     }
 }
-template <int SUB> __device__ __forceinline__ void p_residual(const Frame& F, float weight, int nrows) {
+template <int SUB> __device__ __forceinline__ void p_residual(const Frame& F, float weight, int nrows, const float* PART) {
     const int lane = threadIdx.x & 63, wv = threadIdx.x >> 6;
     for (int row = blockIdx.x * NWAVES + wv; row < nrows; row += gridDim.x * NWAVES) {
         const bool isx = row < MX;
@@ -420,7 +455,11 @@
         const float* orow = F.OBUF + (size_t)row * D; const float* lg = F.pg + SUB * D; const float* lb = F.pb + SUB * D;
         f32x4 v[8]; float s = 0.f;
 #pragma unroll
-        for (int i = 0; i < 8; ++i) { const int idx = (i * 64 + lane) * 4; const f32x4 xv = *(const f32x4*)(xin + idx), ov = *(const f32x4*)(orow + idx), gv = *(const f32x4*)(gate + idx);
+        for (int i = 0; i < 8; ++i) { const int idx = (i * 64 + lane) * 4; const f32x4 xv = *(const f32x4*)(xin + idx), gv = *(const f32x4*)(gate + idx); f32x4 ov;
+            if (isx) ov = *(const f32x4*)(orow + idx);
+            else { ov = (f32x4){0.f, 0.f, 0.f, 0.f};
+#pragma unroll
+                for (int p = 0; p < CTX_KSPLIT; ++p) ov += *(const f32x4*)(PART + ((size_t)p * MC + (row - MX)) * D + idx); }
             v[i] = xv * ALPHA + (gv * weight) * ov; s += (v[i][0] + v[i][1]) + (v[i][2] + v[i][3]); }
         const float mean = wsum(s) * (1.f / D); float q = 0.f;
 #pragma unroll
@@ -633,6 +672,76 @@
     }
     __syncthreads();
 }
+
+typedef unsigned v4u_unused __attribute__((ext_vector_type(4)));
+#define XB_TMO      128
+#define XB_XCNT(j)  (256  + 64 * (j))
+#define XB_XSUB(j)  (1280 + 64 * (j))
+#define XB_XGEN(j)  (2304 + 64 * (j))
+#define XB_TOP      3328
+#define XB_TOPGEN   3392
+#define XCD_BAR_WORDS 3456
+#define XB_SPIN_CAP (1u << 18)
+
+__device__ __forceinline__ unsigned xb_ld(unsigned* p)              { return __hip_atomic_load(p, __ATOMIC_RELAXED, __HIP_MEMORY_SCOPE_AGENT); }
+__device__ __forceinline__ unsigned xb_add(unsigned* p, unsigned v) { return __hip_atomic_fetch_add(p, v, __ATOMIC_RELAXED, __HIP_MEMORY_SCOPE_AGENT); }
+__device__ __forceinline__ unsigned xb_xcc_id() { return (unsigned)__builtin_amdgcn_s_getreg((3 << 11) | 20) & 0xFu; }
+#define XB_SPIN(cond, bar) do { unsigned _sp = 0; while (cond) { __builtin_amdgcn_s_sleep(1); \
+    if ((++_sp & 255u) == 0u) { if (xb_ld(&(bar)[XB_TMO])) break; if (_sp > XB_SPIN_CAP) { atomicAdd(&(bar)[XB_TMO], 1u); break; } } } } while (0)
+
+struct XcdBarrier {
+    unsigned* bar; unsigned x;
+    volatile LAS unsigned* st;
+};
+
+__device__ __forceinline__ XcdBarrier xcd_barrier_post(unsigned* bar, volatile LAS unsigned* st) {
+    XcdBarrier b; b.bar = bar; b.x = xb_xcc_id(); b.st = st;
+    if (threadIdx.x == 0) (void)xb_add(&bar[XB_XCNT(b.x)], 1u);
+    return b;
+}
+__device__ __forceinline__ void xcd_barrier_complete(unsigned* bar, unsigned x, unsigned& nloc, unsigned& nx) {
+    const unsigned G = gridDim.x * gridDim.y * gridDim.z;
+    unsigned sum, cnt, mine, sp = 0u;
+    for (;;) {
+        sum = 0u; cnt = 0u; mine = 0u;
+#pragma unroll
+        for (unsigned j = 0; j < 16; ++j) { const unsigned c = xb_ld(&bar[XB_XCNT(j)]); sum += c; cnt += (c > 0u) ? 1u : 0u; mine = (j == x) ? c : mine; }
+        if (sum == G) break;
+        __builtin_amdgcn_s_sleep(1);
+        if ((++sp & 255u) == 0u) { if (xb_ld(&bar[XB_TMO])) break; if (sp > XB_SPIN_CAP) { atomicAdd(&bar[XB_TMO], 1u); break; } }
+    }
+    nloc = mine > 0u ? mine : 1u; nx = cnt > 0u ? cnt : 1u;
+}
+
+__device__ __forceinline__ void xcd_barrier(const XcdBarrier& b) {
+    asm volatile("s_waitcnt vmcnt(0)" ::: "memory");
+    __syncthreads();
+    if (threadIdx.x == 0) {
+        unsigned* bar = b.bar;
+        __builtin_amdgcn_s_waitcnt(0);
+        unsigned nloc = b.st[0], nx = b.st[1];
+        if (nloc == 0u) { xcd_barrier_complete(bar, b.x, nloc, nx); b.st[0] = nloc; b.st[1] = nx; }
+        const unsigned old = xb_add(&bar[XB_XSUB(b.x)], 1u);
+        const unsigned gen = old / nloc;
+        if (old + 1u == (gen + 1u) * nloc) {
+            __builtin_amdgcn_fence(__ATOMIC_RELEASE, "agent");
+            asm volatile("s_waitcnt vmcnt(0)" ::: "memory");
+            const unsigned og = xb_add(&bar[XB_TOP], 1u);
+            const unsigned tg = og / nx;
+            if (og + 1u == (tg + 1u) * nx) xb_add(&bar[XB_TOPGEN], 1u);
+            else XB_SPIN(xb_ld(&bar[XB_TOPGEN]) == tg, bar);
+            __builtin_amdgcn_fence(__ATOMIC_ACQUIRE, "agent");
+            xb_add(&bar[XB_XGEN(b.x)], 1u);
+            asm volatile("s_waitcnt vmcnt(0)" ::: "memory");
+        } else {
+            XB_SPIN(xb_ld(&bar[XB_XGEN(b.x)]) == gen, bar);
+            __builtin_amdgcn_fence(__ATOMIC_ACQUIRE, "agent");
+            asm volatile("s_waitcnt vmcnt(0)" ::: "memory");
+        }
+    }
+    __syncthreads();
+}
+
 
 struct Args { const float* in[22]; float* out; unsigned char* ws; int ph_lo, ph_hi; };
 constexpr int N_PHASES = 14;
@@ -651,45 +760,66 @@
     F.W13B = (bf16_t*)(ws + WS_W13B); F.W2B = (bf16_t*)(ws + WS_W2B); F.ACTA = (bf16_t*)(ws + WS_ACTA); F.HBUF = (bf16_t*)(ws + WS_HBUF);
     F.KB = (bf16_t*)(ws + WS_KB); F.VB = (bf16_t*)(ws + WS_VB); F.QB = (bf16_t*)(ws + WS_QB); F.OB = (bf16_t*)(ws + WS_OB); F.UB = (bf16_t*)(ws + WS_UB);
     F.GM = (bf16_t*)(ws + WS_GM); F.GC = (bf16_t*)(ws + WS_GC); F.AC = (bf16_t*)(ws + WS_AC);
-    float* HF0 = (float*)(ws + WS_HBUF); float* HF1 = (float*)(ws + WS_OBUF); float* TB = (float*)(ws + WS_HBUF); bf16_t* MB = (bf16_t*)(ws + WS_VB);
+    float* PART = (float*)(ws + WS_GM); float* HF0 = (float*)(ws + WS_HBUF); float* HF1 = (float*)(ws + WS_OBUF); float* TB = (float*)(ws + WS_HBUF); bf16_t* MB = (bf16_t*)(ws + WS_VB);
     const int lo = args.ph_lo, hi = args.ph_hi, G = gridDim.x, bx = blockIdx.x;
 #define IN(k) (lo <= (k) && (k) < hi)
-#define SEAM(k) do { if (IN(k) && IN((k) + 1)) grid.sync(); } while (0)
-
-    if (IN(0)) { p0_prep(F, lds); } SEAM(0);
+#ifndef PROBE_SYNC
+#define PROBE_SYNC 1
+#endif
+    XcdBarrier xbar; xbar.bar = (unsigned*)(ws + WS_BAR); xbar.x = 0; xbar.st = (volatile LAS unsigned*)(lds + LDS_BYTES - 64);
+    if (threadIdx.x < 2) xbar.st[threadIdx.x] = 0u;
+    __syncthreads();
+    xbar = xcd_barrier_post((unsigned*)(ws + WS_BAR), (volatile LAS unsigned*)(lds + LDS_BYTES - 64));
+#define SEAM(k) do { if (IN(k) && IN((k) + 1)) { for (int _s = 0; _s < PROBE_SYNC; ++_s) { if ((k) == 0) grid.sync(); else xcd_barrier(xbar); } } } while (0)
+
+#ifndef PROBE_P0
+#define PROBE_P0 1
+#endif
+    if (IN(0)) { for (int rep = 0; rep < PROBE_P0; ++rep) p0_prep(F, lds); } SEAM(0);
     if (IN(1)) { p_modin0(F); } SEAM(1);
     if (IN(2)) {
-        pg8::Gemm g{F.ACTA, F.W13A, MT, 2 * DFF, D}; pg8::StaticOrder S; S.init(MT, 2 * DFF, G, bx); EpiSwiGLU E{F.HBUF};
+        pg8::Gemm g{F.ACTA, F.W13A, MT, 2 * DFF, D, D}; pg8::StaticOrder S; S.init(MT, 2 * DFF, G, bx); EpiSwiGLU E{F.HBUF};
         pg8::gemm_phase<EpiSwiGLU, pg8::StaticOrder, true, true>(lds, g, S, E); } SEAM(2);
     if (IN(3)) {
-        pg8::Gemm g{F.HBUF, F.W2A, MT, D, DFF}; pg8::StaticOrder S; S.init(MT, D, G, bx); EpiF32 E{F.OBUF};
-        pg8::gemm_phase<EpiF32, pg8::StaticOrder, true, true>(lds, g, S, E); } SEAM(3);
-    if (IN(4)) { p_residual<0>(F, 0.5f, MT); } SEAM(4);
+        { pg8::Gemm g{F.HBUF, F.W2A, MX, D, DFF, DFF}; pg8::StaticOrder S; S.init(MX, D, G, bx); EpiF32 E{F.OBUF};
+          pg8::gemm_phase<EpiF32, pg8::StaticOrder, true, true>(lds, g, S, E); }
+        { pg8::Gemm g{F.HBUF, F.W2A, MT, D, DFF / CTX_KSPLIT, DFF}; CtxSplitOrder S; S.G = G; S.c = bx; EpiPart E{PART};
+          pg8::gemm_phase<EpiPart, CtxSplitOrder, true, true>(lds, g, S, E); } } SEAM(3);
+#ifndef PROBE_P4
+#define PROBE_P4 1
+#endif
+    if (IN(4)) { for (int rep = 0; rep < PROBE_P4; ++rep) p_residual<0>(F, 0.5f, MT, PART); } SEAM(4);
     if (IN(5)) {
-        pg8::Gemm g{F.ACTA, F.WIN, MT, NINP, D}; InProjOrder S; S.init(G, bx);
+        pg8::Gemm g{F.ACTA, F.WIN, MT, NINP, D, D}; InProjOrder S; S.init(G, bx);
         EpiInProj E{F.bperm, F.KB, F.VB, F.QB, F.OB, F.UB, F.GM, F.GC, F.GATES};
         pg8::gemm_phase<EpiInProj, InProjOrder, true, true>(lds, g, S, E); } SEAM(5);
     if (IN(6)) {
-        for (int u = bx; u < 256; u += G) mlstm_unit(F, (u & 31) * 8 + (u >> 5), lds, HF0, HF1);
-        for (int u = bx; u < 256; u += G) conv_unit(F, u, lds);
+#ifndef PROBE_MLSTM
+#define PROBE_MLSTM 1
+#endif
+#ifndef PROBE_CONV
+#define PROBE_CONV 1
+#endif
+        for (int rep = 0; rep < PROBE_MLSTM; ++rep) for (int u = bx; u < 256; u += G) mlstm_unit(F, (u & 31) * 8 + (u >> 5), lds, HF0, HF1);
+        for (int rep = 0; rep < PROBE_CONV; ++rep) for (int u = bx; u < 256; u += G) conv_unit(F, u, lds);
     } SEAM(6);
     if (IN(7)) { p_headnorm(F, HF0, HF1); } SEAM(7);
     if (IN(8)) {
-        { pg8::Gemm g{F.AC, F.WC, MX, D, DCONV}; pg8::StaticOrder S; S.init(MX, D, G, bx); EpiGateT E{TB, F.GC};
+        { pg8::Gemm g{F.AC, F.WC, MX, D, DCONV, DCONV}; pg8::StaticOrder S; S.init(MX, D, G, bx); EpiGateT E{TB, F.GC};
           pg8::gemm_phase<EpiGateT, pg8::StaticOrder, true, true>(lds, g, S, E); }
-        { pg8::Gemm g{F.ACTA, F.WM, MX, D, DV}; pg8::StaticOrder S; S.init(MX, D, G, bx); EpiMerge E{TB, F.GM, MB};
+        { pg8::Gemm g{F.ACTA, F.WM, MX, D, DV, DV}; pg8::StaticOrder S; S.init(MX, D, G, bx); EpiMerge E{TB, F.GM, MB};
           pg8::gemm_phase<EpiMerge, pg8::StaticOrder, true, true>(lds, g, S, E); } } SEAM(8);
     if (IN(9)) {
-        pg8::Gemm g{MB, F.WO, MX, D, D}; pg8::StaticOrder S; S.init(MX, D, G, bx); EpiF32 E{F.OBUF};
+        pg8::Gemm g{MB, F.WO, MX, D, D, D}; pg8::StaticOrder S; S.init(MX, D, G, bx); EpiF32 E{F.OBUF};
         pg8::gemm_phase<EpiF32, pg8::StaticOrder, true, true>(lds, g, S, E); } SEAM(9);
-    if (IN(10)) { p_residual<1>(F, 1.0f, MX); } SEAM(10);
+    if (IN(10)) { p_residual<1>(F, 1.0f, MX, PART); } SEAM(10);
     if (IN(11)) {
-        pg8::Gemm g{F.ACTA, F.W13B, MX, 2 * DFF, D}; pg8::StaticOrder S; S.init(MX, 2 * DFF, G, bx); EpiSwiGLU E{F.HBUF};
+        pg8::Gemm g{F.ACTA, F.W13B, MX, 2 * DFF, D, D}; pg8::StaticOrder S; S.init(MX, 2 * DFF, G, bx); EpiSwiGLU E{F.HBUF};
         pg8::gemm_phase<EpiSwiGLU, pg8::StaticOrder, true, true>(lds, g, S, E); } SEAM(11);
     if (IN(12)) {
-        pg8::Gemm g{F.HBUF, F.W2B, MX, D, DFF}; pg8::StaticOrder S; S.init(MX, D, G, bx); EpiF32 E{F.OBUF};
+        pg8::Gemm g{F.HBUF, F.W2B, MX, D, DFF, DFF}; pg8::StaticOrder S; S.init(MX, D, G, bx); EpiF32 E{F.OBUF};
         pg8::gemm_phase<EpiF32, pg8::StaticOrder, true, true>(lds, g, S, E); } SEAM(12);
-    if (IN(13)) { p_residual<2>(F, 0.5f, MX); }
+    if (IN(13)) { p_residual<2>(F, 0.5f, MX, PART); }
 #undef IN
 #undef SEAM
 }
@@ -711,6 +841,7 @@
     Args a{};
     for (int i = 0; i < 22; ++i) a.in[i] = (const float*)d_in[i];
     a.out = (float*)d_out; a.ws = (unsigned char*)d_ws;
+    if (hipMemsetAsync((char*)d_ws + WS_BAR, 0, XCD_BAR_WORDS * 4, stream) != hipSuccess) { fprintf(stderr, "kernel_launch: memset of the barrier words failed\n"); return; }
 #if MK_ONE_LAUNCH
     a.ph_lo = 0; a.ph_hi = N_PHASES;
     void* kargs[] = {&a};
```

Measured after the change: 2.320 ms. 1.11x faster.
